# Optimization experiments

Measured on AMD Instinct MI355X. Metric: run time of the kernel, lower is better.

The kernel has to match this reference:

```python
"""Two-layer hybrid streaming encoder trunk, one inference step for two request groups.

Layer i uses token mixer (i mod 2): layer 0 = chunk-band attention with a learned
clipped relative-position bias (streaming Conformer / U2 style); layer 1 = multi-head
latent attention with low-rank compressed KV and a decoupled rotary key
(DeepSeek-V3 style). Each layer is one sub-layer:
  shift, scale, gate = split(silu(c) @ W_ada + b_ada)
  h = RMSNorm(x) * (1 + scale) + shift
  x = x + gate * W_out( mixer(h) * silu(z) )   with z a gate path from the mixer's input projection.
All token mixing is chunk-causal with CHUNK = 64 (a frame reads its whole chunk and earlier chunks).

Inputs:
  x_prompt        (BATCH, SEQ, D_MODEL)      first SEQ frames of new streams, positions 0..SEQ-1
  x_sample        (DEC_BATCH, DEC_SEQ, D_MODEL) next frames, positions PAST_LEN..PAST_LEN+DEC_SEQ-1
  cache_a_k/v     (N_LAYERS_A, DEC_BATCH, min(512, PAST_LEN), A_HEADS, A_HEAD_DIM)  newest band rows (k after QK-norm)
  cache_mla_ckv   (N_LAYERS_B, DEC_BATCH, PAST_LEN, KV_LORA)   normalised compressed KV latent
  cache_mla_krope (N_LAYERS_B, DEC_BATCH, PAST_LEN, B_ROPE)    normalised, rotated shared rotary key
  c_prompt (BATCH, D_MODEL), c_sample (DEC_BATCH, D_MODEL)     conditioning vectors
  then the weights.
Output tuple:
  (y_prompt     (BATCH, SEQ, D_MODEL),
   y_sample     (DEC_BATCH, DEC_SEQ, D_MODEL),
   new_a_k_prompt  (N_LAYERS_A, BATCH, min(512, SEQ), A_HEADS, A_HEAD_DIM),   last band rows left by the prompt
   new_a_v_prompt  (N_LAYERS_A, BATCH, min(512, SEQ), A_HEADS, A_HEAD_DIM),
   new_a_k_sample  (N_LAYERS_A, DEC_BATCH, DEC_SEQ, A_HEADS, A_HEAD_DIM),     new rows of the sample frames
   new_a_v_sample  (N_LAYERS_A, DEC_BATCH, DEC_SEQ, A_HEADS, A_HEAD_DIM),
   new_ckv_prompt  (N_LAYERS_B, BATCH, SEQ, KV_LORA),
   new_krope_prompt(N_LAYERS_B, BATCH, SEQ, B_ROPE),
   new_ckv_sample  (N_LAYERS_B, DEC_BATCH, DEC_SEQ, KV_LORA),
   new_krope_sample(N_LAYERS_B, DEC_BATCH, DEC_SEQ, B_ROPE))
"""
import jax, jax.numpy as jnp
from jax import lax

D_MODEL = 1024
BATCH = 32
SEQ = 2048
DEPTH = 2
DEC_BATCH = 8
DEC_SEQ = 32
PAST_LEN = 2048

CHUNK = 64
N_MIXERS = 2
N_LAYERS_A = (DEPTH + 1) // 2
N_LAYERS_B = DEPTH // 2
EPS = 1e-6
NEG_INF = -1e30

A_HEADS = 16
A_HEAD_DIM = D_MODEL // A_HEADS
A_BAND_CHUNKS = 8
A_WINDOW = A_BAND_CHUNKS * CHUNK
REL_CLIP = 128

B_HEADS = 16
B_NOPE = 64
B_ROPE = 32
B_VDIM = 64
KV_LORA = 256
Q_LORA = 384
B_IN = Q_LORA + KV_LORA + B_ROPE + B_HEADS * B_VDIM
ROPE_THETA = 10000.0
Q_BLOCK = 128


def rms_norm(x, g):
    xf = x.astype(jnp.float32)
    y = xf * lax.rsqrt(jnp.mean(xf * xf, axis=-1, keepdims=True) + EPS)
    return (y * g.astype(jnp.float32)).astype(x.dtype)


def ada_norm(x, c, g, w_ada, b_ada):
    mod = jax.nn.silu(c) @ w_ada + b_ada
    shift, scale, gate = jnp.split(mod[:, None, :], 3, axis=-1)
    return rms_norm(x, g) * (1 + scale) + shift, gate


def rotary(x, pos):
    half = x.shape[-1] // 2
    inv = ROPE_THETA ** (-jnp.arange(half, dtype=jnp.float32) / half)
    ang = pos.astype(jnp.float32)[:, None] * inv[None, :]
    cos = jnp.cos(ang)[:, None, :]
    sin = jnp.sin(ang)[:, None, :]
    xf = x.astype(jnp.float32)
    x1, x2 = xf[..., :half], xf[..., half:]
    return jnp.concatenate([x1 * cos - x2 * sin, x2 * cos + x1 * sin], -1).astype(x.dtype)


def chunk_mask(qpos, kpos, n_prev):
    qc = (qpos // CHUNK)[:, None]
    kc = (kpos // CHUNK)[None, :]
    m = (kc <= qc) & (kpos[None, :] >= 0)
    if n_prev is not None:
        m = m & (kc >= qc - n_prev)
    return m


def rel_bias(table, qpos, kpos):
    rel = jnp.clip(qpos[:, None] - kpos[None, :], -REL_CLIP, REL_CLIP) + REL_CLIP
    return table[:, rel].astype(jnp.float32)


def attend(q, k, v, bias, mask, scale):
    s = jnp.einsum('bqhd,bkhd->bhqk', q, k).astype(jnp.float32) * scale
    if bias is not None:
        s = s + bias[None]
    s = jnp.where(mask[None, None], s, NEG_INF)
    p = jax.nn.softmax(s, axis=-1).astype(v.dtype)
    return jnp.einsum('bhqk,bkhd->bqhd', p, v)


def a_project(h, w_in, g_q, g_k):
    B, L, _ = h.shape
    q, k, v, z = jnp.split(h @ w_in, 4, axis=-1)
    q = rms_norm(q.reshape(B, L, A_HEADS, A_HEAD_DIM), g_q)
    k = rms_norm(k.reshape(B, L, A_HEADS, A_HEAD_DIM), g_k)
    v = v.reshape(B, L, A_HEADS, A_HEAD_DIM)
    return q, k, v, z


def a_prompt(h, w_in, g_q, g_k, table, w_out):
    B, S, _ = h.shape
    q, k, v, z = a_project(h, w_in, g_q, g_k)
    n_chunks = S // CHUNK
    pad = A_WINDOW
    band = A_WINDOW + CHUNK
    kp = jnp.pad(k, ((0, 0), (pad, 0), (0, 0), (0, 0)))
    vp = jnp.pad(v, ((0, 0), (pad, 0), (0, 0), (0, 0)))
    qc = q.reshape(B, n_chunks, CHUNK, A_HEADS, A_HEAD_DIM).transpose(1, 0, 2, 3, 4)
    q_off = jnp.arange(CHUNK, dtype=jnp.int32)
    k_off = jnp.arange(band, dtype=jnp.int32)
    scale = A_HEAD_DIM ** -0.5

    def one_chunk(args):
        ci, qi = args
        start = ci * CHUNK
        kb = lax.dynamic_slice_in_dim(kp, start, band, axis=1)
        vb = lax.dynamic_slice_in_dim(vp, start, band, axis=1)
        qpos = start + q_off
        kpos = start - pad + k_off
        return attend(qi, kb, vb, rel_bias(table, qpos, kpos),
                      chunk_mask(qpos, kpos, A_BAND_CHUNKS), scale)

    o = lax.map(one_chunk, (jnp.arange(n_chunks, dtype=jnp.int32), qc))
    o = o.transpose(1, 0, 2, 3, 4).reshape(B, S, A_HEADS * A_HEAD_DIM)
    y = (o * jax.nn.silu(z)) @ w_out
    rows = min(A_WINDOW, S)
    return y, k[:, S - rows:], v[:, S - rows:]


def a_sample(h, cache_k, cache_v, w_in, g_q, g_k, table, w_out):
    B, T, _ = h.shape
    q, k, v, z = a_project(h, w_in, g_q, g_k)
    n_cache = cache_k.shape[1]
    kk = jnp.concatenate([cache_k, k], axis=1)
    vv = jnp.concatenate([cache_v, v], axis=1)
    qpos = PAST_LEN + jnp.arange(T, dtype=jnp.int32)
    kpos = jnp.concatenate([PAST_LEN - n_cache + jnp.arange(n_cache, dtype=jnp.int32), qpos])
    o = attend(q, kk, vv, rel_bias(table, qpos, kpos),
               chunk_mask(qpos, kpos, A_BAND_CHUNKS), A_HEAD_DIM ** -0.5)
    y = (o.reshape(B, T, A_HEADS * A_HEAD_DIM) * jax.nn.silu(z)) @ w_out
    return y, k, v


def mla_inputs(h, pos, w_in, g_cq, w_uq, g_ckv, g_qn, g_qr, g_kr):
    B, L, _ = h.shape
    c_q, c_kv, k_r, z = jnp.split(h @ w_in, [Q_LORA, Q_LORA + KV_LORA, Q_LORA + KV_LORA + B_ROPE], axis=-1)
    q = (rms_norm(c_q, g_cq) @ w_uq).reshape(B, L, B_HEADS, B_NOPE + B_ROPE)
    q = jnp.concatenate([rms_norm(q[..., :B_NOPE], g_qn),
                         rotary(rms_norm(q[..., B_NOPE:], g_qr), pos)], axis=-1)
    c_kv = rms_norm(c_kv, g_ckv)
    k_r = rotary(rms_norm(k_r, g_kr)[:, :, None, :], pos)[:, :, 0, :]
    return q, c_kv, k_r, z


def mla_keys(c_kv, k_r, w_ukv, g_kn):
    B, L, _ = c_kv.shape
    kv = (c_kv @ w_ukv).reshape(B, L, B_HEADS, B_NOPE + B_VDIM)
    k = jnp.concatenate([rms_norm(kv[..., :B_NOPE], g_kn),
                         jnp.broadcast_to(k_r[:, :, None, :], (B, L, B_HEADS, B_ROPE))], axis=-1)
    return k, kv[..., B_NOPE:]


def b_prompt(h, w_in, g_cq, w_uq, g_ckv, w_ukv, g_qn, g_qr, g_kn, g_kr, w_out):
    B, S, _ = h.shape
    pos = jnp.arange(S, dtype=jnp.int32)
    q, c_kv, k_r, z = mla_inputs(h, pos, w_in, g_cq, w_uq, g_ckv, g_qn, g_qr, g_kr)
    k, v = mla_keys(c_kv, k_r, w_ukv, g_kn)
    n_blocks = S // Q_BLOCK
    qb = q.reshape(B, n_blocks, Q_BLOCK, B_HEADS, B_NOPE + B_ROPE).transpose(1, 0, 2, 3, 4)
    q_off = jnp.arange(Q_BLOCK, dtype=jnp.int32)
    scale = (B_NOPE + B_ROPE) ** -0.5

    def one_block(args):
        bi, qi = args
        qpos = bi * Q_BLOCK + q_off
        return attend(qi, k, v, None, chunk_mask(qpos, pos, None), scale)

    o = lax.map(one_block, (jnp.arange(n_blocks, dtype=jnp.int32), qb))
    o = o.transpose(1, 0, 2, 3, 4).reshape(B, S, B_HEADS * B_VDIM)
    y = (o * jax.nn.silu(z)) @ w_out
    return y, c_kv, k_r


def b_sample(h, cache_ckv, cache_kr, w_in, g_cq, w_uq, g_ckv, w_ukv, g_qn, g_qr, g_kn, g_kr, w_out):
    B, T, _ = h.shape
    qpos = PAST_LEN + jnp.arange(T, dtype=jnp.int32)
    q, c_kv, k_r, z = mla_inputs(h, qpos, w_in, g_cq, w_uq, g_ckv, g_qn, g_qr, g_kr)
    k, v = mla_keys(jnp.concatenate([cache_ckv, c_kv], axis=1),
                    jnp.concatenate([cache_kr, k_r], axis=1), w_ukv, g_kn)
    kpos = jnp.arange(PAST_LEN + T, dtype=jnp.int32)
    o = attend(q, k, v, None, chunk_mask(qpos, kpos, None), (B_NOPE + B_ROPE) ** -0.5)
    y = (o.reshape(B, T, B_HEADS * B_VDIM) * jax.nn.silu(z)) @ w_out
    return y, c_kv, k_r


def setup_inputs(seed: int = 0) -> dict:
    key = jax.random.key(seed)
    ks = jax.random.split(key, 32)
    f32 = jnp.float32

    def nrm(k, shape, s):
        return jax.random.normal(k, shape, f32) * s

    def gain(k, shape):
        return 1.0 + 0.02 * jax.random.normal(k, shape, f32)

    a_cache = min(A_WINDOW, PAST_LEN)
    D = D_MODEL
    return {
        "x_prompt": nrm(ks[0], (BATCH, SEQ, D), 1.0),
        "x_sample": nrm(ks[1], (DEC_BATCH, DEC_SEQ, D), 1.0),
        "cache_a_k": nrm(ks[2], (N_LAYERS_A, DEC_BATCH, a_cache, A_HEADS, A_HEAD_DIM), 1.0),
        "cache_a_v": nrm(ks[3], (N_LAYERS_A, DEC_BATCH, a_cache, A_HEADS, A_HEAD_DIM), 1.0),
        "cache_mla_ckv": nrm(ks[4], (N_LAYERS_B, DEC_BATCH, PAST_LEN, KV_LORA), 1.0),
        "cache_mla_krope": nrm(ks[5], (N_LAYERS_B, DEC_BATCH, PAST_LEN, B_ROPE), 1.0),
        "c_prompt": nrm(ks[6], (BATCH, D), 1.0),
        "c_sample": nrm(ks[7], (DEC_BATCH, D), 1.0),
        "norm_g": gain(ks[8], (DEPTH, D)),
        "ada_w": nrm(ks[9], (DEPTH, D, 3 * D), 0.5 * D ** -0.5),
        "ada_b": nrm(ks[10], (DEPTH, 3 * D), 0.02),
        "a_w_in": nrm(ks[11], (N_LAYERS_A, D, 4 * D), D ** -0.5),
        "a_g_q": gain(ks[12], (N_LAYERS_A, A_HEAD_DIM)),
        "a_g_k": gain(ks[13], (N_LAYERS_A, A_HEAD_DIM)),
        "a_rel_bias": nrm(ks[14], (N_LAYERS_A, A_HEADS, 2 * REL_CLIP + 1), 0.5),
        "a_w_out": nrm(ks[15], (N_LAYERS_A, D, D), D ** -0.5),
        "b_w_in": nrm(ks[16], (N_LAYERS_B, D, B_IN), D ** -0.5),
        "b_g_cq": gain(ks[17], (N_LAYERS_B, Q_LORA)),
        "b_w_uq": nrm(ks[18], (N_LAYERS_B, Q_LORA, B_HEADS * (B_NOPE + B_ROPE)), Q_LORA ** -0.5),
        "b_g_ckv": gain(ks[19], (N_LAYERS_B, KV_LORA)),
        "b_w_ukv": nrm(ks[20], (N_LAYERS_B, KV_LORA, B_HEADS * (B_NOPE + B_VDIM)), KV_LORA ** -0.5),
        "b_g_qn": gain(ks[21], (N_LAYERS_B, B_NOPE)),
        "b_g_qr": gain(ks[22], (N_LAYERS_B, B_ROPE)),
        "b_g_kn": gain(ks[23], (N_LAYERS_B, B_NOPE)),
        "b_g_kr": gain(ks[24], (N_LAYERS_B, B_ROPE)),
        "b_w_out": nrm(ks[25], (N_LAYERS_B, B_HEADS * B_VDIM, D), (B_HEADS * B_VDIM) ** -0.5),
    }


def reference(x_prompt, x_sample, cache_a_k, cache_a_v, cache_mla_ckv, cache_mla_krope,
              c_prompt, c_sample, norm_g, ada_w, ada_b,
              a_w_in, a_g_q, a_g_k, a_rel_bias, a_w_out,
              b_w_in, b_g_cq, b_w_uq, b_g_ckv, b_w_ukv, b_g_qn, b_g_qr, b_g_kn, b_g_kr, b_w_out):
    y_p, y_s = x_prompt, x_sample
    akp, avp, aks, avs = [], [], [], []
    bcp, brp, bcs, brs = [], [], [], []
    for i in range(DEPTH):
        j = i // N_MIXERS
        h_p, gate_p = ada_norm(y_p, c_prompt, norm_g[i], ada_w[i], ada_b[i])
        h_s, gate_s = ada_norm(y_s, c_sample, norm_g[i], ada_w[i], ada_b[i])
        if i % N_MIXERS == 0:
            out_p, k_new_p, v_new_p = a_prompt(h_p, a_w_in[j], a_g_q[j], a_g_k[j], a_rel_bias[j], a_w_out[j])
            out_s, k_new_s, v_new_s = a_sample(h_s, cache_a_k[j], cache_a_v[j], a_w_in[j], a_g_q[j],
                                               a_g_k[j], a_rel_bias[j], a_w_out[j])
            akp.append(k_new_p); avp.append(v_new_p); aks.append(k_new_s); avs.append(v_new_s)
        else:
            out_p, ckv_p, kr_p = b_prompt(h_p, b_w_in[j], b_g_cq[j], b_w_uq[j], b_g_ckv[j], b_w_ukv[j],
                                          b_g_qn[j], b_g_qr[j], b_g_kn[j], b_g_kr[j], b_w_out[j])
            out_s, ckv_s, kr_s = b_sample(h_s, cache_mla_ckv[j], cache_mla_krope[j], b_w_in[j], b_g_cq[j],
                                          b_w_uq[j], b_g_ckv[j], b_w_ukv[j], b_g_qn[j], b_g_qr[j],
                                          b_g_kn[j], b_g_kr[j], b_w_out[j])
            bcp.append(ckv_p); brp.append(kr_p); bcs.append(ckv_s); brs.append(kr_s)
        y_p = y_p + gate_p * out_p
        y_s = y_s + gate_s * out_s
    return (y_p, y_s,
            jnp.stack(akp), jnp.stack(avp), jnp.stack(aks), jnp.stack(avs),
            jnp.stack(bcp), jnp.stack(brp), jnp.stack(bcs), jnp.stack(brs))
```

## Files before the change

kernel.hip:

```cpp
#include <hip/hip_runtime.h>
#include <hip/hip_cooperative_groups.h>
#include <cstdio>
#include <cstdint>
namespace cg = cooperative_groups;
#ifndef MULTI_LAUNCH
#define MULTI_LAUNCH 0
#endif
constexpr int DMODEL = 1024, NBP = 32, SEQ = 2048, NBS = 8, TS = 32;
constexpr int MP = NBP * SEQ;
constexpr int M1 = MP + NBS * TS;
constexpr int SA_STRIDE = 576;
constexpr int RA = MP + NBS * SA_STRIDE;
constexpr int SB_STRIDE = 2112;
constexpr int R2 = MP + NBS * SB_STRIDE;
constexpr float EPSN = 1e-6f;
constexpr float LOG2E = 1.4426950408889634f;
constexpr float QSCALE_A = 0.125f * LOG2E;
constexpr float QSCALE_B = 0.10206207261596575f * LOG2E;
namespace pg8 {
#define PG8_LAS __attribute__((address_space(3)))
typedef unsigned short bf16_t;
typedef short bf16x8 __attribute__((ext_vector_type(8)));
typedef float f32x4 __attribute__((ext_vector_type(4)));
typedef unsigned u32x4 __attribute__((ext_vector_type(4)));
constexpr int BM = 256, BK = 64, HALF = 128, HTB = HALF * BK * 2  , STAGE_BYTES = 8 * HTB, NXCD = 8, WGM = 8;

__host__ __device__ __forceinline__ int lds_byte(int r, int c) { const int st = (r >> 4) * 2 + (c >> 5), rr = r & 15, cc = c & 31, ob = rr * 64 + cc * 2; return st * 1024 + (ob ^ (((ob >> 9) & 1) << 5)); }
__host__ __device__ __forceinline__ void stage_rc(int b, int& R, int& C) { const int st = b / 1024, sb = b % 1024, swz = sb ^ (((sb >> 9) & 1) << 5); R = (st >> 1) * 16 + swz / 64; C = (st & 1) * 32 + (swz % 64) / 2; }
__host__ __device__ __forceinline__ int perm32(int rho) { const int n = rho >> 4, i = rho & 15; return 8 * (i >> 2) + 4 * n + (i & 3); }

struct Unit { int pm, pn; };
struct Gemm { const bf16_t* A; const bf16_t* Bt; int M, N, K; };

struct StaticOrder {
    int nM, nN, nwg, G, c;
    __host__ __device__ void init(int M, int N, int G_, int c_) { nM = M / BM; nN = N / BM; nwg = nM * nN; G = G_; c = c_; }
    __host__ __device__ bool next(int i, Unit& u) const {
        const long L = (long)i * G + c; if (L >= nwg) return false;
        int wgid = (int)L; { const int q = nwg / NXCD, r = nwg % NXCD, xcd = wgid % NXCD, off = wgid / NXCD; wgid = (xcd < r ? xcd * (q + 1) : r * (q + 1) + (xcd - r) * q) + off; }
        const int nig = WGM * nN, gid = wgid / nig, fm = gid * WGM, gsz = (nM - fm) < WGM ? (nM - fm) : WGM;
        u.pm = fm + ((wgid % nig) % gsz); u.pn = (wgid % nig) / gsz; return true;
    }
    __device__ __forceinline__ void a_ready(const Unit&) const {}
    __device__ __forceinline__ void done(const Unit&) const {}
};

__device__ __forceinline__ unsigned cvt_pk_bf16(float lo, float hi) { unsigned r; asm volatile("v_cvt_pk_bf16_f32 %0, %1, %2" : "=v"(r) : "v"(lo), "v"(hi)); return r; }
template <class Epi, class Sched, bool ALIGN_EPI = false, bool SP2 = false>
__device__ __forceinline__ void gemm_phase(PG8_LAS unsigned char* lds, const Gemm g, const Sched& S, const Epi& E) {
    const int tid = threadIdx.x, wid = __builtin_amdgcn_readfirstlane(tid >> 6), lane = tid & 63, wr = wid >> 2, wc = wid & 3, fr = lane & 15, fq = lane >> 4;
    const int K = g.K, nt = K / BK;
    unsigned voffA[2], voffB[2];
#pragma unroll
    for (int i = 0; i < 2; ++i) { int R, C; stage_rc(tid * 16 + i * 8192, R, C); const int Rb = Epi::PERM ? ((R & ~31) + perm32(R & 31)) : R;
        voffA[i] = (unsigned)(R * K + C) * 2u; voffB[i] = (unsigned)(Rb * K + C) * 2u; }
    const size_t kstep = (size_t)(BK * 2);
    const size_t hstep = (size_t)HALF * K * 2;
    const size_t tstep = 2 * hstep;
    const unsigned ldsw = (unsigned)wid * 1024u;
    const int aoff = lds_byte(wr * 64 + fr, fq * 8), boff = lds_byte(wc * 32 + fr, fq * 8);
#define PG8_SA(b, h) (((b) * 2 + (h)) * HTB)
#define PG8_SB(b, h) ((4 + (b) * 2 + (h)) * HTB)
#define PG8_STAGE(bufoff, gbase, voff) do { _Pragma("unroll") for (int _i = 0; _i < 2; ++_i) \
        __builtin_amdgcn_global_load_lds((const unsigned*)((const char*)(gbase) + (voff)[_i]), (PG8_LAS unsigned*)(lds + (bufoff) + ldsw + _i * 8192), 16, 0, 0); } while (0)
#define PG8_LDA(dst, b, h) do { _Pragma("unroll") for (int m = 0; m < 4; ++m) _Pragma("unroll") for (int k = 0; k < 2; ++k) dst[m][k] = *(const PG8_LAS bf16x8*)(lds + PG8_SA(b, h) + aoff + m * 2048 + k * 1024); } while (0)
#define PG8_LDB(dst, b, h) do { _Pragma("unroll") for (int n = 0; n < 2; ++n) _Pragma("unroll") for (int k = 0; k < 2; ++k) dst[n][k] = *(const PG8_LAS bf16x8*)(lds + PG8_SB(b, h) + boff + n * 2048 + k * 1024); } while (0)
#define PG8_MMA(ai, bj, At, Bt) do { __builtin_amdgcn_s_setprio(1); _Pragma("unroll") for (int m = 0; m < 4; ++m) _Pragma("unroll") for (int n = 0; n < 2; ++n) _Pragma("unroll") for (int k = 0; k < 2; ++k) \
        acc[ai][bj][m][n] = __builtin_amdgcn_mfma_f32_16x16x32_bf16(Bt[n][k], At[m][k], acc[ai][bj][m][n], 0, 0, 0); __builtin_amdgcn_s_setprio(0); } while (0)
#define PG8_WAIT_V(n) asm volatile("s_waitcnt vmcnt(" #n ")" ::: "memory")
#define PG8_WAIT_L(n) asm volatile("s_waitcnt lgkmcnt(" #n ")" ::: "memory")
#define PG8_BAR __builtin_amdgcn_s_barrier()
#define PG8_SCHED __builtin_amdgcn_sched_barrier(0)
    Unit cur, nxt; int ui = 0;
    if (!S.next(0, cur)) return;
    f32x4 acc[2][2][4][2];
#pragma unroll
    for (int a = 0; a < 2; ++a)
#pragma unroll
        for (int b = 0; b < 2; ++b)
#pragma unroll
            for (int m = 0; m < 4; ++m)
#pragma unroll
                for (int n = 0; n < 2; ++n) acc[a][b][m][n] = (f32x4){0.f, 0.f, 0.f, 0.f};
    bf16x8 At[4][2], B0[2][2], B1[2][2];
    const char* cA = (const char*)g.A + (size_t)cur.pm * tstep; const char* cB = (const char*)g.Bt + (size_t)cur.pn * tstep;
    S.a_ready(cur);
    if constexpr (SP2) {
        PG8_STAGE(PG8_SB(0, 0), cB, voffB); PG8_STAGE(PG8_SB(0, 1), cB + hstep, voffB); PG8_STAGE(PG8_SA(0, 0), cA, voffA); PG8_STAGE(PG8_SA(0, 1), cA + hstep, voffA);
        if (wr == 1) PG8_BAR;
        PG8_WAIT_V(2); PG8_BAR;
        PG8_STAGE(PG8_SB(1, 0), cB + kstep, voffB); PG8_STAGE(PG8_SA(1, 0), cA + kstep, voffA); PG8_STAGE(PG8_SB(1, 1), cB + hstep + kstep, voffB);
        PG8_WAIT_V(6); PG8_BAR;
    } else {
        PG8_STAGE(PG8_SB(0, 0), cB, voffB); PG8_STAGE(PG8_SA(0, 0), cA, voffA); PG8_STAGE(PG8_SB(0, 1), cB + hstep, voffB); PG8_STAGE(PG8_SA(0, 1), cA + hstep, voffA);
        if (wr == 1) PG8_BAR;
        PG8_WAIT_V(4); PG8_BAR;
        PG8_STAGE(PG8_SB(1, 0), cB + kstep, voffB); PG8_STAGE(PG8_SA(1, 0), cA + kstep, voffA); PG8_STAGE(PG8_SB(1, 1), cB + hstep + kstep, voffB);
        PG8_WAIT_V(6); PG8_BAR;
    }
    for (;;) {
        const bool has_next = S.next(ui + 1, nxt);
        const char* nA = has_next ? (const char*)g.A + (size_t)nxt.pm * tstep : cA; const char* nB = has_next ? (const char*)g.Bt + (size_t)nxt.pn * tstep : cB;
        for (int t = 0; t < nt; t += 2) {
            const bool last = (t == nt - 2);
            const char* a1 = cA + (size_t)(t + 1) * kstep;
            const char* a2 = last ? nA : cA + (size_t)(t + 2) * kstep; const char* b2 = last ? nB : cB + (size_t)(t + 2) * kstep;
            const char* a3 = a2 + kstep; const char* b3 = b2 + kstep;
            if (last && has_next) S.a_ready(nxt);
            if constexpr (SP2) {
            PG8_LDB(B0, 0, 0); PG8_LDB(B1, 0, 1); PG8_SCHED; PG8_LDA(At, 0, 0); PG8_STAGE(PG8_SA(1, 1), a1 + hstep, voffA);
            PG8_WAIT_V(8); PG8_WAIT_L(0); PG8_BAR; PG8_MMA(0, 0, At, B0); PG8_MMA(0, 1, At, B1); PG8_BAR; PG8_SCHED;
            PG8_LDA(At, 0, 1); PG8_STAGE(PG8_SB(0, 0), b2, voffB); PG8_STAGE(PG8_SB(0, 1), b2 + hstep, voffB); PG8_STAGE(PG8_SA(0, 0), a2, voffA);
            PG8_WAIT_V(8); PG8_WAIT_L(0); PG8_BAR; PG8_MMA(1, 0, At, B0); PG8_MMA(1, 1, At, B1); PG8_BAR; PG8_SCHED;
            PG8_LDB(B0, 1, 0); PG8_LDB(B1, 1, 1); PG8_SCHED; PG8_LDA(At, 1, 0); PG8_STAGE(PG8_SA(0, 1), a2 + hstep, voffA);
            PG8_WAIT_V(8); PG8_WAIT_L(0); PG8_BAR; PG8_MMA(0, 0, At, B0); PG8_MMA(0, 1, At, B1); PG8_BAR; PG8_SCHED;
            PG8_LDA(At, 1, 1); PG8_STAGE(PG8_SB(1, 0), b3, voffB); PG8_STAGE(PG8_SB(1, 1), b3 + hstep, voffB); PG8_STAGE(PG8_SA(1, 0), a3, voffA);
            PG8_WAIT_V(8); PG8_WAIT_L(0); PG8_BAR; PG8_MMA(1, 0, At, B0); PG8_MMA(1, 1, At, B1); PG8_BAR; PG8_SCHED;
            } else {
            PG8_LDB(B0, 0, 0); PG8_SCHED; PG8_LDA(At, 0, 0); PG8_STAGE(PG8_SA(1, 1), a1 + hstep, voffA);
            PG8_WAIT_L(8); PG8_BAR; PG8_WAIT_L(0); PG8_MMA(0, 0, At, B0); PG8_BAR; PG8_SCHED;
            PG8_LDB(B1, 0, 1); PG8_STAGE(PG8_SB(0, 0), b2, voffB);
            PG8_BAR; PG8_WAIT_L(0); PG8_MMA(0, 1, At, B1); PG8_BAR;
            PG8_LDA(At, 0, 1); PG8_STAGE(PG8_SA(0, 0), a2, voffA);
            PG8_BAR; PG8_WAIT_L(0); PG8_MMA(1, 0, At, B0); PG8_BAR; PG8_SCHED;
            PG8_STAGE(PG8_SB(0, 1), b2 + hstep, voffB);
            PG8_WAIT_V(6); PG8_BAR; PG8_MMA(1, 1, At, B1); PG8_BAR;
            PG8_LDB(B0, 1, 0); PG8_SCHED; PG8_LDA(At, 1, 0); PG8_STAGE(PG8_SA(0, 1), a2 + hstep, voffA);
            PG8_WAIT_L(8); PG8_BAR; PG8_WAIT_L(0); PG8_MMA(0, 0, At, B0); PG8_BAR; PG8_SCHED;
            PG8_LDB(B1, 1, 1); PG8_STAGE(PG8_SB(1, 0), b3, voffB);
            PG8_BAR; PG8_WAIT_L(0); PG8_MMA(0, 1, At, B1); PG8_BAR;
            PG8_LDA(At, 1, 1); PG8_STAGE(PG8_SA(1, 0), a3, voffA);
            PG8_BAR; PG8_WAIT_L(0); PG8_MMA(1, 0, At, B0); PG8_BAR; PG8_SCHED;
            PG8_STAGE(PG8_SB(1, 1), b3 + hstep, voffB);
            PG8_WAIT_V(6); PG8_BAR; PG8_MMA(1, 1, At, B1); PG8_BAR;
            }
        }
        if constexpr (ALIGN_EPI) { if (wr == 0) PG8_BAR; }
        if constexpr (!Epi::AFTER_DRAIN) { E(acc, cur, wr, wc, fr, fq); S.done(cur); }
        if (!has_next) break;
#pragma unroll
        for (int a = 0; a < 2; ++a)
#pragma unroll
            for (int b = 0; b < 2; ++b)
#pragma unroll
                for (int m = 0; m < 4; ++m)
#pragma unroll
                    for (int n = 0; n < 2; ++n) acc[a][b][m][n] = (f32x4){0.f, 0.f, 0.f, 0.f};
        cur = nxt; cA = nA; cB = nB; ++ui;
        if constexpr (ALIGN_EPI) { if (wr == 1) PG8_BAR; }
    }
    PG8_WAIT_V(0);
    if constexpr (!ALIGN_EPI) { if (wr == 0) PG8_BAR; }
    PG8_BAR;
    if constexpr (Epi::AFTER_DRAIN) { E.fused(acc, cur, wr, wc, fr, fq, lds, wid, lane); S.done(cur); }
#undef PG8_SA
#undef PG8_SB
#undef PG8_STAGE
#undef PG8_LDA
#undef PG8_LDB
#undef PG8_MMA
#undef PG8_WAIT_V
#undef PG8_WAIT_L
#undef PG8_BAR
#undef PG8_SCHED
}
typedef unsigned u32x2 __attribute__((ext_vector_type(2)));
typedef float f32x2 __attribute__((ext_vector_type(2)));
typedef __bf16 bf16x2_t __attribute__((ext_vector_type(2)));
__device__ __forceinline__ unsigned pkbf(float lo, float hi) { f32x2 v = {lo, hi}; bf16x2_t b = __builtin_convertvector(v, bf16x2_t); return __builtin_bit_cast(unsigned, b); }
__device__ __forceinline__ u32x2 pk4(f32x4 v) { u32x2 r; r.x = pkbf(v[0], v[1]); r.y = pkbf(v[2], v[3]); return r; }
__device__ __forceinline__ float silu_f(float v) { return v * __builtin_amdgcn_rcpf(1.f + __expf(-v)); }
__device__ __forceinline__ f32x4 silu4(f32x4 v) { f32x4 o; o[0] = silu_f(v[0]); o[1] = silu_f(v[1]); o[2] = silu_f(v[2]); o[3] = silu_f(v[3]); return o; }
__device__ __forceinline__ float ssq4(f32x4 v) { return (v[0] * v[0] + v[1] * v[1]) + (v[2] * v[2] + v[3] * v[3]); }
__device__ __forceinline__ float red_fq(float s) { s += __shfl_xor(s, 16); s += __shfl_xor(s, 32); return s; }

struct EpiAin {
    static constexpr bool PERM = false, AFTER_DRAIN = false;
    bf16_t *Q, *K, *V, *Z; const float *gq, *gk; float *okp, *ovp, *oks, *ovs;
    __device__ __forceinline__ void operator()(const f32x4 (&acc)[2][2][4][2], const Unit& u, int wr, int wc, int fr, int fq) const {
        const int sec = u.pn >> 2, head = (u.pn & 3) * 4 + wc, cb = head * 64 + 4 * fq;
        f32x4 g[2][2];
#pragma unroll
        for (int bj = 0; bj < 2; ++bj)
#pragma unroll
            for (int n = 0; n < 2; ++n) g[bj][n] = (sec < 2) ? *(const f32x4*)((sec == 0 ? gq : gk) + 32 * bj + 16 * n + 4 * fq) : (f32x4){1.f, 1.f, 1.f, 1.f};
#pragma unroll
        for (int ai = 0; ai < 2; ++ai)
#pragma unroll
            for (int m = 0; m < 4; ++m) {
                const int row = u.pm * BM + ai * HALF + wr * 64 + m * 16 + fr;
                f32x4 v[2][2];
#pragma unroll
                for (int bj = 0; bj < 2; ++bj)
#pragma unroll
                    for (int n = 0; n < 2; ++n) v[bj][n] = acc[ai][bj][m][n];
                if (sec < 2) {
                    float s = (ssq4(v[0][0]) + ssq4(v[0][1])) + (ssq4(v[1][0]) + ssq4(v[1][1]));
                    s = red_fq(s);
                    const float r = rsqrtf(s * (1.f / 64.f) + EPSN) * (sec == 0 ? QSCALE_A : 1.f);
#pragma unroll
                    for (int bj = 0; bj < 2; ++bj)
#pragma unroll
                        for (int n = 0; n < 2; ++n) v[bj][n] = v[bj][n] * g[bj][n] * r;
                } else if (sec == 3) {
#pragma unroll
                    for (int bj = 0; bj < 2; ++bj)
#pragma unroll
                        for (int n = 0; n < 2; ++n) v[bj][n] = silu4(v[bj][n]);
                }
                if (sec == 0 || sec == 3) {
                    bf16_t* d = (sec == 0 ? Q : Z) + (size_t)row * 1024 + cb;
#pragma unroll
                    for (int bj = 0; bj < 2; ++bj)
#pragma unroll
                        for (int n = 0; n < 2; ++n) *(u32x2*)(d + 32 * bj + 16 * n) = pk4(v[bj][n]);
                } else {
                    size_t drow; float* of = nullptr;
                    if (row < MP) { drow = (size_t)row; const int pos = row & (SEQ - 1); if (pos >= SEQ - 512) of = (sec == 1 ? okp : ovp) + ((size_t)((row >> 11) * 512 + pos - (SEQ - 512))) * 1024; }
                    else { const int rs = row - MP; drow = (size_t)MP + (size_t)(rs >> 5) * SA_STRIDE + 512 + (rs & 31); of = (sec == 1 ? oks : ovs) + (size_t)rs * 1024; }
                    bf16_t* d = (sec == 1 ? K : V) + drow * 1024 + cb;
#pragma unroll
                    for (int bj = 0; bj < 2; ++bj)
#pragma unroll
                        for (int n = 0; n < 2; ++n) { *(u32x2*)(d + 32 * bj + 16 * n) = pk4(v[bj][n]); if (of) *(f32x4*)(of + cb + 32 * bj + 16 * n) = v[bj][n]; }
                }
                asm volatile("" ::: "memory");
            }
    }
};
struct EpiRes {
    static constexpr bool PERM = false, AFTER_DRAIN = false;
    const float *xp, *xs; float *yp, *ys; const float* gate;
    bf16_t* YG; const float* G1; float* ssq;
    __device__ __forceinline__ void operator()(const f32x4 (&acc)[2][2][4][2], const Unit& u, int wr, int wc, int fr, int fq) const {
        const int cb = u.pn * 256 + wc * 64 + 4 * fq;
#pragma unroll
        for (int ai = 0; ai < 2; ++ai)
#pragma unroll
            for (int m = 0; m < 4; ++m) {
                const int row = u.pm * BM + ai * HALF + wr * 64 + m * 16 + fr;
                const float* xi; float* yo; int bb;
                if (row < MP) { xi = xp + (size_t)row * 1024; yo = yp + (size_t)row * 1024; bb = row >> 11; }
                else { const int rs = row - MP; xi = xs + (size_t)rs * 1024; yo = ys + (size_t)rs * 1024; bb = NBP + (rs >> 5); }
                const float* gp = gate + (size_t)bb * 3072;
                float sq = 0.f;
#pragma unroll
                for (int bj = 0; bj < 2; ++bj)
#pragma unroll
                    for (int n = 0; n < 2; ++n) { const int c = cb + 32 * bj + 16 * n; const f32x4 o = *(const f32x4*)(xi + c) + *(const f32x4*)(gp + c) * acc[ai][bj][m][n]; *(f32x4*)(yo + c) = o;
                        if (YG) { sq += ssq4(o); *(u32x2*)(YG + (size_t)row * 1024 + c) = pk4(o * *(const f32x4*)(G1 + (size_t)bb * 1024 + c)); } }
                if (YG) { sq = red_fq(sq); if (fq == 0) atomicAdd(ssq + row, sq); }
                asm volatile("" ::: "memory");
            }
    }
};
struct EpiBin {
    static constexpr bool PERM = false, AFTER_DRAIN = false;
    bf16_t* Z; float* RAW; const float* ssq; const float* SW;
    __device__ __forceinline__ void operator()(const f32x4 (&acc)[2][2][4][2], const Unit& u, int wr, int wc, int fr, int fq) const {
        const int cb = u.pn * 256 + wc * 64 + 4 * fq;
#pragma unroll
        for (int ai = 0; ai < 2; ++ai)
#pragma unroll
            for (int m = 0; m < 4; ++m) {
                const int row = u.pm * BM + ai * HALF + wr * 64 + m * 16 + fr;
                const int bb = row < MP ? (row >> 11) : NBP + ((row - MP) >> 5);
                const float r = rsqrtf(ssq[row] * (1.f / 1024.f) + EPSN);
                const float* sw = SW + (size_t)bb * 1792;
#pragma unroll
                for (int bj = 0; bj < 2; ++bj)
#pragma unroll
                    for (int n = 0; n < 2; ++n) { const int c = cb + 32 * bj + 16 * n;
                        const f32x4 v = acc[ai][bj][m][n] * r + *(const f32x4*)(sw + c);
                        if (u.pn < 4) *(u32x2*)(Z + (size_t)row * 1024 + c) = pk4(silu4(v));
                        else *(f32x4*)(RAW + (size_t)row * 768 + (c - 1024)) = v; }
                asm volatile("" ::: "memory");
            }
    }
};
struct EpiUq {
    static constexpr bool PERM = false, AFTER_DRAIN = false;
    bf16_t* Q; const float *gqn, *gqr, *CS;
    __device__ __forceinline__ void operator()(const f32x4 (&acc)[2][2][4][2], const Unit& u, int wr, int wc, int fr, int fq) const {
        if (u.pn < 4) {
            const int head = u.pn * 4 + wc;
#pragma unroll
            for (int ai = 0; ai < 2; ++ai)
#pragma unroll
                for (int m = 0; m < 4; ++m) {
                    const int row = u.pm * BM + ai * HALF + wr * 64 + m * 16 + fr;
                    float s = (ssq4(acc[ai][0][m][0]) + ssq4(acc[ai][0][m][1])) + (ssq4(acc[ai][1][m][0]) + ssq4(acc[ai][1][m][1]));
                    s = red_fq(s);
                    const float r = rsqrtf(s * (1.f / 64.f) + EPSN) * QSCALE_B;
                    bf16_t* d = Q + (size_t)row * 1536 + head * 96 + 4 * fq;
#pragma unroll
                    for (int bj = 0; bj < 2; ++bj)
#pragma unroll
                        for (int n = 0; n < 2; ++n) *(u32x2*)(d + 32 * bj + 16 * n) = pk4(acc[ai][bj][m][n] * *(const f32x4*)(gqn + 32 * bj + 16 * n + 4 * fq) * r);
                    asm volatile("" ::: "memory");
                }
        } else {
#pragma unroll
            for (int ai = 0; ai < 2; ++ai)
#pragma unroll
                for (int m = 0; m < 4; ++m) {
                    const int row = u.pm * BM + ai * HALF + wr * 64 + m * 16 + fr;
                    const int pos = row < MP ? (row & (SEQ - 1)) : SEQ + ((row - MP) & 31);
#pragma unroll
                    for (int bj = 0; bj < 2; ++bj) {
                        const int hr = (u.pn - 4) * 8 + wc * 2 + bj;
                        float s = ssq4(acc[ai][bj][m][0]) + ssq4(acc[ai][bj][m][1]);
                        s = red_fq(s);
                        const float r = rsqrtf(s * (1.f / 32.f) + EPSN);
                        const f32x4 x1 = acc[ai][bj][m][0] * *(const f32x4*)(gqr + 4 * fq) * r, x2 = acc[ai][bj][m][1] * *(const f32x4*)(gqr + 16 + 4 * fq) * r;
                        const f32x4 cs = *(const f32x4*)(CS + pos * 32 + 4 * fq), sn = *(const f32x4*)(CS + pos * 32 + 16 + 4 * fq);
                        bf16_t* d = Q + (size_t)row * 1536 + hr * 96 + 64 + 4 * fq;
                        *(u32x2*)d = pk4((x1 * cs - x2 * sn) * QSCALE_B); *(u32x2*)(d + 16) = pk4((x2 * cs + x1 * sn) * QSCALE_B);
                        asm volatile("" ::: "memory");
                    }
                }
        }
    }
};
struct EpiUkv {
    static constexpr bool PERM = false, AFTER_DRAIN = false;
    bf16_t *KN, *VB; const float* gkn;
    __device__ __forceinline__ void operator()(const f32x4 (&acc)[2][2][4][2], const Unit& u, int wr, int wc, int fr, int fq) const {
        const bool isk = u.pn < 4; const int head = (u.pn & 3) * 4 + wc;
#pragma unroll
        for (int ai = 0; ai < 2; ++ai)
#pragma unroll
            for (int m = 0; m < 4; ++m) {
                const int row = u.pm * BM + ai * HALF + wr * 64 + m * 16 + fr;
                float r = 1.f;
                if (isk) { float s = (ssq4(acc[ai][0][m][0]) + ssq4(acc[ai][0][m][1])) + (ssq4(acc[ai][1][m][0]) + ssq4(acc[ai][1][m][1])); s = red_fq(s); r = rsqrtf(s * (1.f / 64.f) + EPSN); }
                bf16_t* d = (isk ? KN : VB) + (size_t)row * 1024 + head * 64 + 4 * fq;
#pragma unroll
                for (int bj = 0; bj < 2; ++bj)
#pragma unroll
                    for (int n = 0; n < 2; ++n) { const f32x4 gg = isk ? *(const f32x4*)(gkn + 32 * bj + 16 * n + 4 * fq) : (f32x4){1.f, 1.f, 1.f, 1.f}; *(u32x2*)(d + 32 * bj + 16 * n) = pk4(acc[ai][bj][m][n] * gg * r); }
                asm volatile("" ::: "memory");
            }
    }
};
}
namespace at {
#define ALAS __attribute__((address_space(3)))
typedef unsigned short bf16_t;
typedef short bf16x8 __attribute__((ext_vector_type(8)));
typedef short s16x4 __attribute__((ext_vector_type(4)));
typedef float f32x16 __attribute__((ext_vector_type(16)));
typedef float f32x4 __attribute__((ext_vector_type(4)));
typedef unsigned u32x4 __attribute__((ext_vector_type(4)));
typedef unsigned u32x2 __attribute__((ext_vector_type(2)));
constexpr int KROW = 144, VROW = 144, RROW = 80;
constexpr int KBUF = 64 * KROW, VBUF = 64 * VROW, RBUF = 64 * RROW, STAGE = KBUF + VBUF + RBUF;
constexpr int NSTAGE = 2, TBL_OFF = NSTAGE * STAGE, LDS_BYTES = TBL_OFF + 1280;
struct AttnUnit { int qrow0, nq, krow0, nt, lastvalid, head, c0, tf; };
__device__ __forceinline__ int crow(int r, int hi) { return (r & 3) + 8 * (r >> 2) + 4 * hi; }

template <bool MLA>
__device__ __forceinline__ void attn_unit(ALAS unsigned char* lds, const AttnUnit u, const bf16_t* __restrict__ Q, const bf16_t* __restrict__ Kn, const bf16_t* __restrict__ Kr,
                                          const bf16_t* __restrict__ V, const bf16_t* __restrict__ Z, bf16_t* __restrict__ U, const float* __restrict__ tbl) {
    const int tid = threadIdx.x, lane = tid & 63, wid = __builtin_amdgcn_readfirstlane(tid >> 6), l32 = lane & 31, hi = lane >> 5;
    const int ci = wid >> 1, qh = wid & 1;
    const bool active = ci * 64 + qh * 32 < u.nq;
    const int cq = u.c0 + ci;
    constexpr int QS = MLA ? 1536 : 1024, HS = MLA ? 96 : 64, ND0 = MLA ? 6 : 4;
    constexpr float THR = 8.f;
    ALAS float* tb = (ALAS float*)(lds + TBL_OFF);
    if (!MLA) { if (tid < 320) tb[tid] = tid < 257 ? (tbl[(size_t)u.head * 257 + tid] - tbl[(size_t)u.head * 257 + 256]) * LOG2E : 0.f; }
    const int qrow = u.qrow0 + (active ? ci * 64 + qh * 32 : 0) + l32;
    bf16x8 qf[ND0];
#pragma unroll
    for (int d0 = 0; d0 < ND0; ++d0) qf[d0] = *(const bf16x8*)(Q + (size_t)qrow * QS + u.head * HS + d0 * 16 + hi * 8);
    const char* kbase = (const char*)(Kn + (size_t)u.krow0 * 1024 + u.head * 64);
    const char* vbase = (const char*)(V + (size_t)u.krow0 * 1024 + u.head * 64);
    const char* rbase = MLA ? (const char*)(Kr + (size_t)u.krow0 * 32) : nullptr;
    const unsigned koff = (unsigned)(((tid >> 3) * 1024 + (tid & 7) * 8) * 2);
    const int vkvq = (tid & 3) + 4 * ((tid >> 6) & 3), vdq = (tid >> 2) & 15;
    const unsigned voff = (unsigned)(((vkvq * 4) * 1024 + vdq * 4) * 2);
    const int vpos8 = (vkvq & ~3) + ((vkvq & 1) << 1) + ((vkvq >> 1) & 1);
    const unsigned roff = (unsigned)(((((tid - 256) >> 2) & 63) * 32 + (tid & 3) * 8) * 2);
    u32x4 kreg[1]; u32x2 vreg[1][4]; u32x4 rreg[1];
#define AT_GLOAD(ti, sx) do { const int tl_ = (ti) < u.nt ? (ti) : u.nt - 1; \
        kreg[sx] = *(const u32x4*)(kbase + (size_t)tl_ * 131072 + koff); \
        if (tid < 256) { const char* vb_ = vbase + (size_t)tl_ * 131072; \
            vreg[sx][0] = *(const u32x2*)(vb_ + voff); vreg[sx][1] = *(const u32x2*)(vb_ + voff + 2048); vreg[sx][2] = *(const u32x2*)(vb_ + 4096 + voff); vreg[sx][3] = *(const u32x2*)(vb_ + 4096 + voff + 2048); } \
        else if (MLA) { rreg[sx] = *(const u32x4*)(rbase + (size_t)tl_ * 4096 + roff); } } while (0)
#define AT_SWRITE(st, sx) do { ALAS unsigned char* sb_ = lds + (st) * STAGE; \
        *(ALAS u32x4*)(sb_ + (tid >> 3) * KROW + (tid & 7) * 16) = kreg[sx]; \
        if (tid < 256) { \
            _Pragma("unroll") for (int jj_ = 0; jj_ < 4; ++jj_) { const int d_ = 4 * vdq + jj_; u32x2 o_; \
                const unsigned sel_ = (jj_ & 1) ? 0x07060302u : 0x05040100u; \
                if (jj_ < 2) { o_.x = __builtin_amdgcn_perm(vreg[sx][1].x, vreg[sx][0].x, sel_); o_.y = __builtin_amdgcn_perm(vreg[sx][3].x, vreg[sx][2].x, sel_); } \
                else         { o_.x = __builtin_amdgcn_perm(vreg[sx][1].y, vreg[sx][0].y, sel_); o_.y = __builtin_amdgcn_perm(vreg[sx][3].y, vreg[sx][2].y, sel_); } \
                *(ALAS u32x2*)(sb_ + KBUF + d_ * VROW + vpos8 * 8) = o_; } } \
        else if (MLA) { const int t2_ = tid - 256; *(ALAS u32x4*)(sb_ + KBUF + VBUF + (t2_ >> 2) * RROW + (t2_ & 3) * 16) = rreg[sx]; } } while (0)
    float mref = 0.f;
    bool first = true;
    f32x16 negm = f32x16{}; asm volatile("" : "+v"(negm));
    f32x16 o0 = f32x16{}, o1 = f32x16{}, o2 = f32x16{};
    u32x4 onesw; { const unsigned v1 = (l32 == 0 || l32 == 4) ? 0x3f803f80u : 0u; onesw = (u32x4){v1, v1, v1, v1}; }
    const bf16x8 onesf = __builtin_bit_cast(bf16x8, onesw);
    f32x16 p[2];
    const int tgl = (qh * 32 + l32 + 128 - 4 * hi) * 4;
#define AT_QK(t, sg) do { const int kc_ = u.tf + (t); ALAS unsigned char* sb_ = lds + (sg) * STAGE; ALAS unsigned char* kb_ = sb_ + l32 * KROW + hi * 16; \
        bool near_ = false; \
        if (!MLA) { near_ = cq - kc_ < 3; \
            if (near_) { ALAS unsigned char* tp_ = (ALAS unsigned char*)tb + tgl + 256 * (cq - kc_); \
                _Pragma("unroll") for (int blk = 0; blk < 2; ++blk) _Pragma("unroll") for (int r = 0; r < 16; ++r) p[blk][r] = *(const ALAS float*)(tp_ - 4 * (32 * blk + (r & 3) + 8 * (r >> 2))) - mref; } } \
        bf16x8 ka_[4], kb2_[4]; ALAS unsigned char* rb_ = sb_ + KBUF + VBUF + l32 * RROW + hi * 16; \
        _Pragma("unroll") for (int d0 = 0; d0 < 4; ++d0) ka_[d0] = *(const ALAS bf16x8*)(kb_ + d0 * 32); \
        _Pragma("unroll") for (int d0 = 0; d0 < 4; ++d0) kb2_[d0] = *(const ALAS bf16x8*)(kb_ + 32 * KROW + d0 * 32); \
        __builtin_amdgcn_sched_barrier(0); \
        if (near_) p[0] = __builtin_amdgcn_mfma_f32_32x32x16_bf16(ka_[0], qf[0], p[0], 0, 0, 0); else p[0] = __builtin_amdgcn_mfma_f32_32x32x16_bf16(ka_[0], qf[0], negm, 0, 0, 0); \
        _Pragma("unroll") for (int d0 = 1; d0 < 4; ++d0) p[0] = __builtin_amdgcn_mfma_f32_32x32x16_bf16(ka_[d0], qf[d0], p[0], 0, 0, 0); \
        if (MLA) { __builtin_amdgcn_sched_barrier(0); ka_[0] = *(const ALAS bf16x8*)(rb_); ka_[1] = *(const ALAS bf16x8*)(rb_ + 32); ka_[2] = *(const ALAS bf16x8*)(rb_ + 32 * RROW); ka_[3] = *(const ALAS bf16x8*)(rb_ + 32 * RROW + 32); __builtin_amdgcn_sched_barrier(0); } \
        if (near_) p[1] = __builtin_amdgcn_mfma_f32_32x32x16_bf16(kb2_[0], qf[0], p[1], 0, 0, 0); else p[1] = __builtin_amdgcn_mfma_f32_32x32x16_bf16(kb2_[0], qf[0], negm, 0, 0, 0); \
        _Pragma("unroll") for (int d0 = 1; d0 < 4; ++d0) p[1] = __builtin_amdgcn_mfma_f32_32x32x16_bf16(kb2_[d0], qf[d0], p[1], 0, 0, 0); \
        if (MLA) { p[0] = __builtin_amdgcn_mfma_f32_32x32x16_bf16(ka_[0], qf[4], p[0], 0, 0, 0); p[1] = __builtin_amdgcn_mfma_f32_32x32x16_bf16(ka_[2], qf[4], p[1], 0, 0, 0); \
                   p[0] = __builtin_amdgcn_mfma_f32_32x32x16_bf16(ka_[1], qf[ND0 - 1], p[0], 0, 0, 0); p[1] = __builtin_amdgcn_mfma_f32_32x32x16_bf16(ka_[3], qf[ND0 - 1], p[1], 0, 0, 0); } \
        if ((t) == u.nt - 1 && u.lastvalid < 64) { _Pragma("unroll") for (int r = 0; r < 16; ++r) p[1][r] = -__builtin_inff(); } } while (0)
#define AT_SMPV(t, sg) do { ALAS unsigned char* vb_ = lds + (sg) * STAGE + KBUF + l32 * VROW + hi * 16; \
        bf16x8 vf_[2][4]; \
        _Pragma("unroll") for (int dblk = 0; dblk < 2; ++dblk) _Pragma("unroll") for (int j = 0; j < 4; ++j) vf_[dblk][j] = *(const ALAS bf16x8*)(vb_ + dblk * 32 * VROW + j * 32); \
        __builtin_amdgcn_sched_barrier(0); \
        float rm = p[0][0]; \
        _Pragma("unroll") for (int r = 1; r < 16; ++r) rm = fmaxf(rm, p[0][r]); \
        _Pragma("unroll") for (int r = 0; r < 16; ++r) rm = fmaxf(rm, p[1][r]); \
        rm = fmaxf(rm, __shfl_xor(rm, 32)); \
        if (first || __any(rm > THR)) { \
            const float dl = first ? rm : fmaxf(rm, 0.f); mref += dl; \
            _Pragma("unroll") for (int r = 0; r < 16; ++r) { p[0][r] -= dl; p[1][r] -= dl; } \
            _Pragma("unroll") for (int r = 0; r < 16; ++r) negm[r] = -mref; \
            asm volatile("" : "+v"(negm)); \
            if (!first) { const float al = __builtin_amdgcn_exp2f(-dl); o2[0] *= al; \
                _Pragma("unroll") for (int r = 0; r < 16; ++r) { o0[r] *= al; o1[r] *= al; } } \
            first = false; } \
        _Pragma("unroll") for (int blk = 0; blk < 2; ++blk) _Pragma("unroll") for (int r = 0; r < 16; ++r) p[blk][r] = __builtin_amdgcn_exp2f(p[blk][r]); \
        bf16x8 pk[4]; \
        _Pragma("unroll") for (int j = 0; j < 4; ++j) { u32x4 w; const int b = j >> 1, r0 = 8 * (j & 1); \
            w.x = pg8::pkbf(p[b][r0 + 0], p[b][r0 + 1]); w.y = pg8::pkbf(p[b][r0 + 2], p[b][r0 + 3]); w.z = pg8::pkbf(p[b][r0 + 4], p[b][r0 + 5]); w.w = pg8::pkbf(p[b][r0 + 6], p[b][r0 + 7]); \
            pk[j] = __builtin_bit_cast(bf16x8, w); } \
        _Pragma("unroll") for (int j = 0; j < 4; ++j) { \
            o0 = __builtin_amdgcn_mfma_f32_32x32x16_bf16(vf_[0][j], pk[j], o0, 0, 0, 0); \
            o1 = __builtin_amdgcn_mfma_f32_32x32x16_bf16(vf_[1][j], pk[j], o1, 0, 0, 0); \
            o2 = __builtin_amdgcn_mfma_f32_32x32x16_bf16(onesf, pk[j], o2, 0, 0, 0); } } while (0)
#define AT_TAKE(t) (active && (u.tf + (t)) <= cq && (MLA || (u.tf + (t)) >= cq - 8))
    AT_GLOAD(0, 0); AT_SWRITE(0, 0);
    __syncthreads();
    for (int ti = 0; ti < u.nt; ++ti) {
        const bool more = ti + 1 < u.nt;
        if (more) AT_GLOAD(ti + 1, 0);
        if (AT_TAKE(ti)) { AT_QK(ti, ti & 1); AT_SMPV(ti, ti & 1); }
        if (more) AT_SWRITE((ti + 1) & 1, 0);
        __syncthreads();
    }
#undef AT_QK
#undef AT_SMPV
#undef AT_TAKE
    if (active) {
        const float inv = 1.f / o2[0];
        const size_t ob = (size_t)qrow * 1024 + u.head * 64 + 4 * hi;
#pragma unroll
        for (int dblk = 0; dblk < 2; ++dblk)
#pragma unroll
            for (int g = 0; g < 4; ++g) {
                const u32x2 zz = *(const u32x2*)(Z + ob + 32 * dblk + 8 * g);
                const float z0 = __uint_as_float(zz.x << 16), z1 = __uint_as_float(zz.x & 0xffff0000u), z2 = __uint_as_float(zz.y << 16), z3 = __uint_as_float(zz.y & 0xffff0000u);
                const f32x16& o = dblk == 0 ? o0 : o1;
                u32x2 w; w.x = pg8::pkbf(o[4 * g + 0] * inv * z0, o[4 * g + 1] * inv * z1); w.y = pg8::pkbf(o[4 * g + 2] * inv * z2, o[4 * g + 3] * inv * z3);
                *(u32x2*)(U + ob + 32 * dblk + 8 * g) = w;
            }
    }
#undef AT_GLOAD
#undef AT_SWRITE
}
__device__ __forceinline__ bool prompt_unit(int k, int G, int bid, int& bh, int& qb) {
    if (G == 256) { if (k >= 16) return false; const int x = bid & 7, j = bid >> 3; bh = (4 * k + (j >> 3)) * 8 + x; qb = ((j & 7) + k) & 7; return true; }
    const int u = bid + k * G; if (u >= 4096) return false; bh = u >> 3; qb = u & 7; return true;
}
}
#define LAS __attribute__((address_space(3)))
typedef unsigned short bf16;
typedef unsigned v4u __attribute__((ext_vector_type(4)));
typedef unsigned v2u __attribute__((ext_vector_type(2)));
typedef float f32x4 __attribute__((ext_vector_type(4)));
constexpr size_t MiB = 1u << 20;
constexpr size_t WS_MOD = 0;
constexpr size_t MOD_BYTES = 2 * 40 * 3072 * 4;
constexpr size_t WS_BAR = 1 * MiB - 16384;
constexpr size_t WS_CS = 1 * MiB;
constexpr size_t WS_G1 = 2 * MiB;
constexpr size_t WS_SW = 2 * MiB + 256 * 1024;
constexpr size_t WS_SSQ = 3 * MiB;
constexpr size_t WS_W_AIN = 4 * MiB, WS_W_AOUT = 12 * MiB, WS_W_BIN = 14 * MiB, WS_W_UQ = 18 * MiB, WS_W_UKV = 20 * MiB, WS_W_BOUT = 22 * MiB;
constexpr size_t WS_H = 24 * MiB;
constexpr size_t WS_CKV = 153 * MiB;
constexpr size_t WS_KR = 194 * MiB;
constexpr size_t WS_X = 200 * MiB;
constexpr size_t WS_QA = WS_X, WS_KA = WS_X + 129 * MiB, WS_VA = WS_X + 267 * MiB, WS_ZA = WS_X + 405 * MiB;
constexpr size_t WS_YG = WS_ZA;
constexpr size_t WS_ZB = WS_X, WS_RAW = WS_X + 129 * MiB, WS_QB = WS_RAW, WS_CQ = WS_X + 322 * MiB, WS_KN = WS_X + 371 * MiB, WS_VB = WS_X + 532 * MiB;
constexpr size_t WS_END = WS_X + 694 * MiB;
static_assert((size_t)M1 * 1024 * 2 <= 129 * MiB && (size_t)RA * 1024 * 2 <= 138 * MiB && (size_t)M1 * 768 * 4 <= 193 * MiB && (size_t)M1 * 384 * 2 <= 49 * MiB && (size_t)R2 * 1024 * 2 <= 161 * MiB, "ws map");
static_assert((size_t)R2 * 256 * 2 <= 41 * MiB && (size_t)R2 * 32 * 2 <= 6 * MiB && WS_ZA + 129 * MiB <= WS_END && WS_VB + 161 * MiB <= WS_END && WS_END <= 1024 * MiB, "ws map");
constexpr size_t O_YP = 0, O_YS = 67108864, O_AKP = 67371008, O_AVP = 84148224, O_AKS = 100925440, O_AVS = 101187584, O_CKVP = 101449728, O_KRP = 118226944, O_CKVS = 120324096, O_KRS = 120389632;
constexpr int LDS_TOTAL = 147456, LDS_MISC = 131072 + 320;
static_assert(at::LDS_BYTES <= LDS_TOTAL && pg8::STAGE_BYTES <= LDS_TOTAL, "LDS");

__device__ __forceinline__ float wave_sum(float v) {
#pragma unroll
    for (int o = 1; o < 64; o <<= 1) v += __shfl_xor(v, o);
    return v;
}
__device__ __forceinline__ unsigned pk2(float lo, float hi) { return pg8::pkbf(lo, hi); }
__device__ __forceinline__ int src_col(int gemm, int g) {
    const int lc = ((g >> 3) * 8 + (g & 3) * 2 + ((g >> 2) & 1)) * 32;
    switch (gemm) {
    case 2: if (lc < 1024) return 672 + lc; if (lc < 1408) return lc - 1024; if (lc < 1664) return 384 + (lc - 1408); if (lc < 1696) return 640 + (lc - 1664); return -1;
    case 3: if (lc < 1024) return (lc >> 6) * 96 + (lc & 63); return ((lc - 1024) >> 5) * 96 + 64;
    case 4: if (lc < 1024) return (lc >> 6) * 128 + (lc & 63); return ((lc - 1024) >> 6) * 128 + 64 + (lc & 63);
    default: return lc;
    }
}
__device__ __forceinline__ void transpose_item(const float* W, int K, int Nsrc, int sc, bf16* WT, int g, int k0, LAS float* scr, int lane) {
#pragma unroll 8
    for (int i = 0; i < 32; ++i) { const int kk = 2 * i + (lane >> 5); scr[kk * 33 + (lane & 31)] = sc >= 0 ? W[(size_t)(k0 + kk) * Nsrc + sc + (lane & 31)] : 0.f; }
    asm volatile("s_waitcnt lgkmcnt(0)" ::: "memory");
    const int c = lane & 7;
#pragma unroll
    for (int j = 0; j < 4; ++j) { const int n = (lane >> 3) + 8 * j; const LAS float* s = scr + (8 * c) * 33 + n;
        v4u o; o.x = pk2(s[0 * 33], s[1 * 33]); o.y = pk2(s[2 * 33], s[3 * 33]); o.z = pk2(s[4 * 33], s[5 * 33]); o.w = pk2(s[6 * 33], s[7 * 33]);
        *(v4u*)(WT + (size_t)(32 * g + n) * K + k0 + 8 * c) = o; }
    asm volatile("s_waitcnt lgkmcnt(0)" ::: "memory");
}
__device__ __forceinline__ void cvt8(const float* s, bf16* d) { const f32x4 a = *(const f32x4*)s, b = *(const f32x4*)(s + 4); v4u o; o.x = pk2(a[0], a[1]); o.y = pk2(a[2], a[3]); o.z = pk2(b[0], b[1]); o.w = pk2(b[2], b[3]); *(v4u*)d = o; }

#define GAS __attribute__((address_space(1)))
#define RLX_AGENT __ATOMIC_RELAXED, __HIP_MEMORY_SCOPE_AGENT
#define XB_TMO      128
#define XB_XCNT(j)  (256  + 64 * (j))
#define XB_XSUB(j)  (1280 + 64 * (j))
#define XB_XGEN(j)  (2304 + 64 * (j))
#define XB_TOP      3328
#define XB_TOPGEN   3392
#define XCD_BAR_WORDS 3456
#define XB_SPIN_CAP (1u << 18)

__device__ __forceinline__ unsigned xb_ld(unsigned* p)              { return __hip_atomic_load(p, __ATOMIC_RELAXED, __HIP_MEMORY_SCOPE_AGENT); }
__device__ __forceinline__ unsigned xb_add(unsigned* p, unsigned v) { return __hip_atomic_fetch_add(p, v, __ATOMIC_RELAXED, __HIP_MEMORY_SCOPE_AGENT); }
__device__ __forceinline__ unsigned xb_xcc_id() { return (unsigned)__builtin_amdgcn_s_getreg((3 << 11) | 20) & 0xFu; }
#define XB_SPIN(cond, bar) do { unsigned _sp = 0; while (cond) { __builtin_amdgcn_s_sleep(1); \
    if ((++_sp & 255u) == 0u) { if (xb_ld(&(bar)[XB_TMO])) break; if (_sp > XB_SPIN_CAP) { atomicAdd(&(bar)[XB_TMO], 1u); break; } } } } while (0)

struct XcdBarrier {
    unsigned* bar; unsigned x;
    volatile LAS unsigned* st;
};

__device__ __forceinline__ XcdBarrier xcd_barrier_post(unsigned* bar, volatile LAS unsigned* st) {
    XcdBarrier b; b.bar = bar; b.x = xb_xcc_id(); b.st = st;
    if (threadIdx.x == 0) (void)xb_add(&bar[XB_XCNT(b.x)], 1u);
    return b;
}
__device__ __forceinline__ void xcd_barrier_complete(unsigned* bar, unsigned x, unsigned& nloc, unsigned& nx) {
    const unsigned G = gridDim.x * gridDim.y * gridDim.z;
    unsigned sum, cnt, mine, sp = 0u;
    for (;;) {
        sum = 0u; cnt = 0u; mine = 0u;
#pragma unroll
        for (unsigned j = 0; j < 16; ++j) { const unsigned c = xb_ld(&bar[XB_XCNT(j)]); sum += c; cnt += (c > 0u) ? 1u : 0u; mine = (j == x) ? c : mine; }
        if (sum == G) break;
        __builtin_amdgcn_s_sleep(1);
        if ((++sp & 255u) == 0u) { if (xb_ld(&bar[XB_TMO])) break; if (sp > XB_SPIN_CAP) { atomicAdd(&bar[XB_TMO], 1u); break; } }
    }
    nloc = mine > 0u ? mine : 1u; nx = cnt > 0u ? cnt : 1u;
}

__device__ __forceinline__ void xcd_barrier(const XcdBarrier& b) {
    asm volatile("s_waitcnt vmcnt(0)" ::: "memory");
    __syncthreads();
    if (threadIdx.x == 0) {
        unsigned* bar = b.bar;
        __builtin_amdgcn_s_waitcnt(0);
        unsigned nloc = b.st[0], nx = b.st[1];
        if (nloc == 0u) { xcd_barrier_complete(bar, b.x, nloc, nx); b.st[0] = nloc; b.st[1] = nx; }
        const unsigned old = xb_add(&bar[XB_XSUB(b.x)], 1u);
        const unsigned gen = old / nloc;
        if (old + 1u == (gen + 1u) * nloc) {
            __builtin_amdgcn_fence(__ATOMIC_RELEASE, "agent");
            asm volatile("s_waitcnt vmcnt(0)" ::: "memory");
            const unsigned og = xb_add(&bar[XB_TOP], 1u);
            const unsigned tg = og / nx;
            if (og + 1u == (tg + 1u) * nx) xb_add(&bar[XB_TOPGEN], 1u);
            else XB_SPIN(xb_ld(&bar[XB_TOPGEN]) == tg, bar);
            __builtin_amdgcn_fence(__ATOMIC_ACQUIRE, "agent");
            xb_add(&bar[XB_XGEN(b.x)], 1u);
            asm volatile("s_waitcnt vmcnt(0)" ::: "memory");
        } else {
            XB_SPIN(xb_ld(&bar[XB_XGEN(b.x)]) == gen, bar);
            __builtin_amdgcn_fence(__ATOMIC_ACQUIRE, "agent");
            asm volatile("s_waitcnt vmcnt(0)" ::: "memory");
        }
    }
    __syncthreads();
}

struct Args { const float* in[26]; float* out; unsigned char* ws; int ph_lo, ph_hi; };

__device__ __forceinline__ void adanorm_rows(const float* xp, const float* xs, const float* g, const float* mod, bf16* H, int gw, int NGW, int lane) {
    for (int grp = gw; grp < M1 / 4; grp += NGW) {
        const int row0 = grp * 4;
        const float* xr; int bb;
        if (row0 < MP) { xr = xp + (size_t)row0 * 1024; bb = row0 >> 11; } else { xr = xs + (size_t)(row0 - MP) * 1024; bb = NBP + ((row0 - MP) >> 5); }
        const float* md = mod + (size_t)bb * 3072;
        f32x4 v[4][4]; float s[4];
#pragma unroll
        for (int q = 0; q < 4; ++q) { s[q] = 0.f;
#pragma unroll
            for (int j = 0; j < 4; ++j) v[q][j] = *(const f32x4*)(xr + (size_t)q * 1024 + 4 * lane + 256 * j); }
#pragma unroll
        for (int q = 0; q < 4; ++q)
#pragma unroll
            for (int j = 0; j < 4; ++j) s[q] += pg8::ssq4(v[q][j]);
#pragma unroll
        for (int o = 1; o < 64; o <<= 1) {
#pragma unroll
            for (int q = 0; q < 4; ++q) s[q] += __shfl_xor(s[q], o); }
#pragma unroll
        for (int q = 0; q < 4; ++q) s[q] = rsqrtf(s[q] * (1.f / 1024.f) + EPSN);
#pragma unroll
        for (int j = 0; j < 4; ++j) { const int c = 4 * lane + 256 * j;
            const f32x4 gg = *(const f32x4*)(g + c) * (*(const f32x4*)(md + 1024 + c) + 1.f), sh = *(const f32x4*)(md + c);
#pragma unroll
            for (int q = 0; q < 4; ++q) { const f32x4 h = v[q][j] * s[q] * gg + sh;
                v2u o; o.x = pk2(h[0], h[1]); o.y = pk2(h[2], h[3]); *(v2u*)(H + (size_t)(row0 + q) * 1024 + c) = o; } }
    }
}

__global__ void __launch_bounds__(512, 2) hybrid_fwd(Args args) {
    extern __shared__ __attribute__((aligned(16))) unsigned char lds_raw[];
    LAS unsigned char* lds = (LAS unsigned char*)lds_raw;
    const int tid = threadIdx.x, lane = tid & 63, wave = __builtin_amdgcn_readfirstlane(tid >> 6);
    const int G = gridDim.x, bid = blockIdx.x;
    const int gw = bid * 8 + wave, NGW = G * 8;
    const int gt = bid * 512 + tid, NGT = G * 512;
    const int lo = args.ph_lo, hi = args.ph_hi;
    volatile LAS unsigned* MISC = (volatile LAS unsigned*)(lds + LDS_MISC);
    if (tid < 16) MISC[tid] = 0u;
    __syncthreads();
    XcdBarrier bar; bar.bar = nullptr; bar.x = 0; bar.st = nullptr;
    if (hi - lo > 1) bar = xcd_barrier_post((unsigned*)(args.ws + WS_BAR), MISC + 8);
#ifndef PHMASK
#define PHMASK 0x7ff
#endif
#ifndef PROBE_SYNC
#define PROBE_SYNC 0
#endif
#ifndef PROBE_REP
#define PROBE_REP 0
#endif
#define REP(k) for (int rep_ = 0; rep_ < 1 + ((PROBE_REP >> (k)) & 1); ++rep_)
#define IN(k) (((PHMASK >> (k)) & 1) && lo <= (k) && (k) < hi)
typedef const __attribute__((address_space(4))) Args* KArgs;
#define PHASE_ARGS() KArgs A = (KArgs)__builtin_amdgcn_kernarg_segment_ptr(); asm volatile("" : "+s"(A)); unsigned char* ws = A->ws; float* out = A->out; (void)ws; (void)out
#define WSP(T, off) ((T*)(ws + (off)))
#define SEAM(k) do { if (IN(k) && IN((k) + 1)) { if ((k) == 0) cg::this_grid().sync(); else xcd_barrier(bar); } } while (0)

    if (IN(0)) REP(0) {
        PHASE_ARGS();
        float* mod = WSP(float, WS_MOD); float* CS = WSP(float, WS_CS);
        bf16 *W_AIN = WSP(bf16, WS_W_AIN), *W_AOUT = WSP(bf16, WS_W_AOUT), *W_BIN = WSP(bf16, WS_W_BIN), *W_UQ = WSP(bf16, WS_W_UQ), *W_UKV = WSP(bf16, WS_W_UKV), *W_BOUT = WSP(bf16, WS_W_BOUT);
        bf16 *KA = WSP(bf16, WS_KA), *VA = WSP(bf16, WS_VA), *CKV = WSP(bf16, WS_CKV), *KR = WSP(bf16, WS_KR);
        {
            LAS float* scr = (LAS float*)(lds + wave * 10240);
            constexpr int I0 = 16 * 128, I1 = 16 * 32, I2 = 16 * 56, I3 = 6 * 48, I4 = 4 * 64, I5 = 16 * 32;
            for (int it = gw; it < I0 + I1 + I2 + I3 + I4 + I5; it += NGW) {
                int r = it;
                if (r < I0) { const int g = r % 128; transpose_item(A->in[11], 1024, 4096, src_col(0, g), W_AIN, g, (r / 128) * 64, scr, lane); continue; } r -= I0;
                if (r < I1) { const int g = r % 32; transpose_item(A->in[15], 1024, 1024, src_col(1, g), W_AOUT, g, (r / 32) * 64, scr, lane); continue; } r -= I1;
                if (r < I2) { const int g = r % 56; transpose_item(A->in[16], 1024, 1696, src_col(2, g), W_BIN, g, (r / 56) * 64, scr, lane); continue; } r -= I2;
                if (r < I3) { const int g = r % 48; transpose_item(A->in[18], 384, 1536, src_col(3, g), W_UQ, g, (r / 48) * 64, scr, lane); continue; } r -= I3;
                if (r < I4) { const int g = r % 64; transpose_item(A->in[20], 256, 2048, src_col(4, g), W_UKV, g, (r / 64) * 64, scr, lane); continue; } r -= I4;
                { const int g = r % 32; transpose_item(A->in[25], 1024, 1024, src_col(5, g), W_BOUT, g, (r / 32) * 64, scr, lane); }
            }
        }
        for (int it = bid; it < 2 * 48; it += G) {
            const int l = it / 48, jb = it % 48;
            LAS float* sl = (LAS float*)(lds + wave * 10240);
            float acc[40];
#pragma unroll
            for (int b = 0; b < 40; ++b) acc[b] = 0.f;
            for (int pass = 0; pass < 2; ++pass) {
                const int k0 = (wave + 8 * pass) * 64;
                for (int e = lane; e < 40 * 64; e += 64) { const int bb = e >> 6, k = e & 63; const float c = bb < NBP ? A->in[6][(size_t)bb * 1024 + k0 + k] : A->in[7][(size_t)(bb - NBP) * 1024 + k0 + k]; sl[e] = c / (1.f + __expf(-c)); }
                asm volatile("s_waitcnt lgkmcnt(0)" ::: "memory");
                const float* W = A->in[9] + (size_t)l * 1024 * 3072 + (size_t)k0 * 3072 + jb * 64 + lane;
                for (int k = 0; k < 64; k += 4) {
                    const float w0 = W[(size_t)k * 3072], w1 = W[(size_t)(k + 1) * 3072], w2 = W[(size_t)(k + 2) * 3072], w3 = W[(size_t)(k + 3) * 3072];
#pragma unroll
                    for (int b = 0; b < 40; ++b) { const f32x4 sv = *(const LAS f32x4*)(sl + b * 64 + k); acc[b] += (sv[0] * w0 + sv[1] * w1) + (sv[2] * w2 + sv[3] * w3); }
                }
                asm volatile("s_waitcnt lgkmcnt(0)" ::: "memory");
            }
            __syncthreads();
            LAS float* red = (LAS float*)lds;
#pragma unroll
            for (int b = 0; b < 40; ++b) red[(wave * 40 + b) * 64 + lane] = acc[b];
            __syncthreads();
            for (int e = tid; e < 40 * 64; e += 512) { const int b = e >> 6, j = e & 63; float sum = A->in[10][(size_t)l * 3072 + jb * 64 + j];
#pragma unroll
                for (int w = 0; w < 8; ++w) sum += red[(w * 40 + b) * 64 + j];
                mod[((size_t)l * 40 + b) * 3072 + jb * 64 + j] = sum; }
            __syncthreads();
        }
        for (int i = gt; i < NBS * SA_STRIDE * 128; i += NGT) {
            const int c8 = i & 127, rr = (i >> 7) % SA_STRIDE, bs = (i >> 7) / SA_STRIDE;
            const size_t d = ((size_t)MP + (size_t)bs * SA_STRIDE + rr) * 1024 + c8 * 8;
            if (rr < 512) { const size_t s = ((size_t)bs * 512 + rr) * 1024 + c8 * 8; cvt8(A->in[2] + s, KA + d); cvt8(A->in[3] + s, VA + d); }
            else if (rr >= 544) { *(v4u*)(KA + d) = (v4u){0, 0, 0, 0}; *(v4u*)(VA + d) = (v4u){0, 0, 0, 0}; }
        }
        for (int i = gt; i < NBS * SB_STRIDE * 32; i += NGT) {
            const int c8 = i & 31, rr = (i >> 5) % SB_STRIDE, bs = (i >> 5) / SB_STRIDE;
            const size_t d = ((size_t)MP + (size_t)bs * SB_STRIDE + rr) * 256 + c8 * 8;
            if (rr < 2048) cvt8(A->in[4] + ((size_t)bs * 2048 + rr) * 256 + c8 * 8, CKV + d);
            else if (rr >= 2080) *(v4u*)(CKV + d) = (v4u){0, 0, 0, 0};
        }
        for (int i = gt; i < NBS * SB_STRIDE * 4; i += NGT) {
            const int c8 = i & 3, rr = (i >> 2) % SB_STRIDE, bs = (i >> 2) / SB_STRIDE;
            const size_t d = ((size_t)MP + (size_t)bs * SB_STRIDE + rr) * 32 + c8 * 8;
            if (rr < 2048) cvt8(A->in[5] + ((size_t)bs * 2048 + rr) * 32 + c8 * 8, KR + d);
            else if (rr >= 2080) *(v4u*)(KR + d) = (v4u){0, 0, 0, 0};
        }
        { float* SSQ = WSP(float, WS_SSQ); for (int i = gt; i < M1; i += NGT) SSQ[i] = 0.f; }
        for (int i = gt; i < 2112 * 16; i += NGT) {
            const int pos = i >> 4, k = i & 15;
            const float inv = exp2f(-(float)k * (13.287712379549449f / 16.f));
            const float ang = (float)pos * inv;
            const double tr = (double)ang * 0.15915494309189535;
            const float fr = (float)(tr - floor(tr + 0.5));
            CS[pos * 32 + k] = __builtin_amdgcn_cosf(fr); CS[pos * 32 + 16 + k] = __builtin_amdgcn_sinf(fr);
        }
    }
    SEAM(0);
    if (IN(1)) REP(1) { PHASE_ARGS();
        const float* mod1 = WSP(float, WS_MOD) + 40 * 3072;
        {
            float* G1 = WSP(float, WS_G1); const float* g1 = A->in[8] + 1024;
            for (int i = gt; i < 40 * 1024; i += NGT) { const int bb = i >> 10, c = i & 1023; G1[i] = g1[c] * (1.f + mod1[(size_t)bb * 3072 + 1024 + c]); }
            float* SW = WSP(float, WS_SW); const bf16* WB = WSP(bf16, WS_W_BIN);
            for (int lc = gw; lc < 1792; lc += NGW) {
                const int lg = lc >> 5, pn = lg >> 3, rem = lg & 7, crow_ = (pn * 8 + (rem & 1) * 4 + (rem >> 1)) * 32 + (lc & 31);
                const v4u w0 = *(const v4u*)(WB + (size_t)crow_ * 1024 + 16 * lane), w1 = *(const v4u*)(WB + (size_t)crow_ * 1024 + 16 * lane + 8);
                float wf[16];
#pragma unroll
                for (int e = 0; e < 4; ++e) { wf[2 * e] = __uint_as_float(w0[e] << 16); wf[2 * e + 1] = __uint_as_float(w0[e] & 0xffff0000u); wf[8 + 2 * e] = __uint_as_float(w1[e] << 16); wf[8 + 2 * e + 1] = __uint_as_float(w1[e] & 0xffff0000u); }
                for (int bb = 0; bb < 40; ++bb) { const float* sh = mod1 + (size_t)bb * 3072 + 16 * lane; float a = 0.f;
#pragma unroll
                    for (int e = 0; e < 4; ++e) { const f32x4 x = *(const f32x4*)(sh + 4 * e); a += (x[0] * wf[4 * e] + x[1] * wf[4 * e + 1]) + (x[2] * wf[4 * e + 2] + x[3] * wf[4 * e + 3]); }
                    a = wave_sum(a); if (lane == 0) SW[(size_t)bb * 1792 + lc] = a; }
            }
        }
        adanorm_rows(A->in[0], A->in[1], A->in[8], WSP(float, WS_MOD), WSP(bf16, WS_H), gw, NGW, lane); }
    SEAM(1);
    if (IN(2)) REP(2) {
        PHASE_ARGS();
        int Kop = 1024; asm volatile("" : "+s"(Kop)); pg8::Gemm g{WSP(bf16, WS_H), WSP(bf16, WS_W_AIN), M1, 4096, Kop}; pg8::StaticOrder S; S.init(M1, 4096, G, bid);
        pg8::EpiAin E{WSP(bf16, WS_QA), WSP(bf16, WS_KA), WSP(bf16, WS_VA), WSP(bf16, WS_ZA), A->in[12], A->in[13], out + O_AKP, out + O_AVP, out + O_AKS, out + O_AVS};
        pg8::gemm_phase<pg8::EpiAin, pg8::StaticOrder, true, true>(lds, g, S, E);
    }
    SEAM(2);
    if (IN(3)) REP(3) {
        PHASE_ARGS();
        bf16 *QA = WSP(bf16, WS_QA), *KA = WSP(bf16, WS_KA), *VA = WSP(bf16, WS_VA), *ZA = WSP(bf16, WS_ZA), *H = WSP(bf16, WS_H); const float* tblp = A->in[14];
        __syncthreads();
        { int bh, qb;
          for (int k = 0; at::prompt_unit(k, G, bid, bh, qb); ++k) {
            at::AttnUnit a; const int b = bh >> 4, c0 = 4 * qb, tf = c0 > 8 ? c0 - 8 : 0;
            a.qrow0 = b * SEQ + 256 * qb; a.nq = 256; a.krow0 = b * SEQ + 64 * tf; a.nt = c0 + 3 - tf + 1; a.lastvalid = 64; a.head = bh & 15; a.c0 = c0; a.tf = tf;
            at::attn_unit<false>(lds, a, QA, KA, nullptr, VA, ZA, H, tblp);
          } }
        for (int s = bid; s < 128; s += G) {
            at::AttnUnit a; const int bs = s >> 4;
            a.qrow0 = MP + bs * TS; a.nq = 32; a.krow0 = MP + bs * SA_STRIDE; a.nt = 9; a.lastvalid = 32; a.head = s & 15; a.c0 = 8; a.tf = 0;
            at::attn_unit<false>(lds, a, QA, KA, nullptr, VA, ZA, H, tblp);
        }
    }
    SEAM(3);
    if (IN(4)) REP(4) {
        PHASE_ARGS();
        int Kop = 1024; asm volatile("" : "+s"(Kop)); pg8::Gemm g{WSP(bf16, WS_H), WSP(bf16, WS_W_AOUT), M1, 1024, Kop}; pg8::StaticOrder S; S.init(M1, 1024, G, bid);
        pg8::EpiRes E{A->in[0], A->in[1], out + O_YP, out + O_YS, WSP(float, WS_MOD) + 2048, WSP(bf16, WS_YG), WSP(float, WS_G1), WSP(float, WS_SSQ)};
        pg8::gemm_phase<pg8::EpiRes, pg8::StaticOrder, true, true>(lds, g, S, E);
    }
    if (IN(4) && IN(6)) { xcd_barrier(bar); }
    if (IN(6)) REP(6) {
        PHASE_ARGS();
        int Kop = 1024; asm volatile("" : "+s"(Kop)); pg8::Gemm g{WSP(bf16, WS_YG), WSP(bf16, WS_W_BIN), M1, 1792, Kop}; pg8::StaticOrder S; S.init(M1, 1792, G, bid);
        pg8::EpiBin E{WSP(bf16, WS_ZB), WSP(float, WS_RAW), WSP(float, WS_SSQ), WSP(float, WS_SW)};
        pg8::gemm_phase<pg8::EpiBin, pg8::StaticOrder, true, true>(lds, g, S, E);
    }
    SEAM(6);
    if (IN(7)) REP(7) {
        PHASE_ARGS();
        const float* RAW = WSP(float, WS_RAW); const float* CS = WSP(float, WS_CS); bf16 *CQ = WSP(bf16, WS_CQ), *CKV = WSP(bf16, WS_CKV), *KR = WSP(bf16, WS_KR);
        const float *gcq = A->in[17], *gckv = A->in[19], *gkr = A->in[24];
        for (int row = gw; row < M1; row += NGW) {
            const float* rw = RAW + (size_t)row * 768;
            int pos; size_t drow, orow;
            if (row < MP) { pos = row & (SEQ - 1); drow = (size_t)row; orow = (size_t)row; }
            else { const int rs = row - MP; pos = SEQ + (rs & 31); drow = (size_t)MP + (size_t)(rs >> 5) * SB_STRIDE + 2048 + (rs & 31); orow = (size_t)rs; }
            float* ockv = (row < MP ? out + O_CKVP : out + O_CKVS) + orow * 256;
            float* okr = (row < MP ? out + O_KRP : out + O_KRS) + orow * 32;
            float q[6]; float s = 0.f;
#pragma unroll
            for (int j = 0; j < 6; ++j) { q[j] = rw[lane + 64 * j]; s += q[j] * q[j]; }
            float r = rsqrtf(wave_sum(s) * (1.f / 384.f) + EPSN);
#pragma unroll
            for (int j = 0; j < 6; ++j) { const float v = q[j] * r * gcq[lane + 64 * j]; const unsigned b = pk2(v, 0.f); CQ[(size_t)row * 384 + lane + 64 * j] = (bf16)(b & 0xffffu); }
            const f32x4 kv = *(const f32x4*)(rw + 384 + 4 * lane);
            r = rsqrtf(wave_sum(pg8::ssq4(kv)) * (1.f / 256.f) + EPSN);
            const f32x4 kvn = kv * r * *(const f32x4*)(gckv + 4 * lane);
            *(f32x4*)(ockv + 4 * lane) = kvn;
            { v2u o; o.x = pk2(kvn[0], kvn[1]); o.y = pk2(kvn[2], kvn[3]); *(v2u*)(CKV + drow * 256 + 4 * lane) = o; }
            const float kr = lane < 32 ? rw[640 + lane] : 0.f;
            r = rsqrtf(wave_sum(kr * kr) * (1.f / 32.f) + EPSN);
            const float kn = kr * r * (lane < 32 ? gkr[lane] : 0.f);
            const float pr = __shfl_xor(kn, 16);
            const float cs = CS[pos * 32 + (lane & 15)], sn = CS[pos * 32 + 16 + (lane & 15)];
            const float ro = (lane & 16) ? (kn * cs + pr * sn) : (kn * cs - pr * sn);
            if (lane < 32) { okr[lane] = ro; const unsigned b = pk2(ro, 0.f); KR[drow * 32 + lane] = (bf16)(b & 0xffffu); }
        }
    }
    SEAM(7);
    if (IN(8)) REP(8) {
        { PHASE_ARGS(); int Kop = 384; asm volatile("" : "+s"(Kop)); pg8::Gemm g{WSP(bf16, WS_CQ), WSP(bf16, WS_W_UQ), M1, 1536, Kop}; pg8::StaticOrder S; S.init(M1, 1536, G, bid);
          pg8::EpiUq E{WSP(bf16, WS_QB), A->in[21], A->in[22], WSP(float, WS_CS)};
          pg8::gemm_phase<pg8::EpiUq, pg8::StaticOrder, true, true>(lds, g, S, E); }
        __syncthreads();
        { PHASE_ARGS(); int Kop = 256; asm volatile("" : "+s"(Kop)); pg8::Gemm g{WSP(bf16, WS_CKV), WSP(bf16, WS_W_UKV), R2, 2048, Kop}; pg8::StaticOrder S; S.init(R2, 2048, G, bid);
          pg8::EpiUkv E{WSP(bf16, WS_KN), WSP(bf16, WS_VB), A->in[23]};
          pg8::gemm_phase<pg8::EpiUkv, pg8::StaticOrder, true, true>(lds, g, S, E); }
    }
    SEAM(8);
    if (IN(9)) REP(9) {
        PHASE_ARGS();
        bf16 *QB = WSP(bf16, WS_QB), *KN = WSP(bf16, WS_KN), *KR = WSP(bf16, WS_KR), *VB = WSP(bf16, WS_VB), *ZB = WSP(bf16, WS_ZB), *H = WSP(bf16, WS_H);
        __syncthreads();
        { int bh, qb;
          for (int k = 0; at::prompt_unit(k, G, bid, bh, qb); ++k) {
            at::AttnUnit a; const int b = bh >> 4;
            a.qrow0 = b * SEQ + 256 * qb; a.nq = 256; a.krow0 = b * SEQ; a.nt = 4 * qb + 4; a.lastvalid = 64; a.head = bh & 15; a.c0 = 4 * qb; a.tf = 0;
            at::attn_unit<true>(lds, a, QB, KN, KR, VB, ZB, H, nullptr);
          } }
        for (int s = bid; s < 128; s += G) {
            at::AttnUnit a; const int bs = s >> 4;
            a.qrow0 = MP + bs * TS; a.nq = 32; a.krow0 = MP + bs * SB_STRIDE; a.nt = 33; a.lastvalid = 32; a.head = s & 15; a.c0 = 32; a.tf = 0;
            at::attn_unit<true>(lds, a, QB, KN, KR, VB, ZB, H, nullptr);
        }
    }
    SEAM(9);
    if (IN(10)) REP(10) {
        PHASE_ARGS();
        int Kop = 1024; asm volatile("" : "+s"(Kop)); pg8::Gemm g{WSP(bf16, WS_H), WSP(bf16, WS_W_BOUT), M1, 1024, Kop}; pg8::StaticOrder S; S.init(M1, 1024, G, bid);
        pg8::EpiRes E{out + O_YP, out + O_YS, out + O_YP, out + O_YS, WSP(float, WS_MOD) + 40 * 3072 + 2048, nullptr, nullptr, nullptr};
        pg8::gemm_phase<pg8::EpiRes, pg8::StaticOrder, true, true>(lds, g, S, E);
    }
#if PROBE_SYNC
    if (hi - lo > 1) { for (int q = 0; q < 18; ++q) cg::this_grid().sync(); }
#endif
#undef IN
#undef SEAM
}

constexpr int N_PHASES = 11;
extern "C" void kernel_launch(void* const* d_in, const int* in_sizes, int n_in, void* d_out, int out_size, void* d_ws, size_t ws_size, hipStream_t stream) {
    static int grid = 0;
    if (grid == 0) {
        if (n_in != 26 || ws_size < WS_END) { fprintf(stderr, "kernel_launch: unexpected inputs (n_in %d, ws %zu, need %zu)\n", n_in, ws_size, (size_t)WS_END); grid = -1; return; }
        int dev = 0, cus = 0, per_cu = 0;
        hipGetDevice(&dev); hipDeviceGetAttribute(&cus, hipDeviceAttributeMultiprocessorCount, dev);
        hipFuncSetAttribute((const void*)hybrid_fwd, hipFuncAttributeMaxDynamicSharedMemorySize, LDS_TOTAL);
        hipOccupancyMaxActiveBlocksPerMultiprocessor(&per_cu, (const void*)hybrid_fwd, 512, LDS_TOTAL);
        if (per_cu < 1) { fprintf(stderr, "kernel_launch: occupancy query says %d blocks per CU\n", per_cu); per_cu = 1; }
        (void)hipGetLastError();
        grid = cus * per_cu;
    }
    if (grid < 0) return;
    hipMemsetAsync((char*)d_ws + WS_BAR, 0, 16384, stream);
    Args a{};
    for (int i = 0; i < 26; ++i) a.in[i] = (const float*)d_in[i];
    a.out = (float*)d_out; a.ws = (unsigned char*)d_ws;
#if MULTI_LAUNCH
    for (int p = 0; p < N_PHASES; ++p) { a.ph_lo = p; a.ph_hi = p + 1; hipLaunchKernelGGL(hybrid_fwd, dim3(grid), dim3(512), LDS_TOTAL, stream, a); }
#else
    a.ph_lo = 0; a.ph_hi = N_PHASES;
    void* kargs[] = {&a};
    hipError_t e = hipLaunchCooperativeKernel((const void*)hybrid_fwd, dim3(grid), dim3(512), kargs, LDS_TOTAL, stream);
    if (e != hipSuccess) fprintf(stderr, "cooperative launch failed: %s (grid %d)\n", hipGetErrorString(e), grid);
#endif
}
```

Baseline: 3.163 ms.

## Fold MLA latent RMSNorm into in-projection epilogue and drop normalisation phase

Removes the separate row-wise normalisation phase and its grid barrier. The in-projection GEMM epilogue now writes the unnormalised, gamma-scaled compressed Q and KV latents directly as bf16 and accumulates per-row sum-of-squares atomically. The downstream up-projection epilogues apply the deferred RMS factor algebraically. The rope-key and fp32 cache outputs move to a work-queue loop after the UKV GEMM. Separately, attention drops the ones-vector MFMA used for the softmax row sum in favour of a scalar running sum, and interleaves the two QK MFMA chains. The cost is extra atomics, bf16 storage of unnormalised values, which is a precision risk, and a new queue counter whose reset is not visible in this code.

```diff
diff --git a/kernel.hip b/kernel.hip
--- a/kernel.hip
+++ b/kernel.hip
@@ -256,9 +256,10 @@
 };
 struct EpiBin {
     static constexpr bool PERM = false, AFTER_DRAIN = false;
-    bf16_t* Z; float* RAW; const float* ssq; const float* SW;
+    bf16_t* Z; bf16_t* CQ; bf16_t* CKV; float* RAW2; const float* ssq; const float* SW; const float* gcq; const float* gckv; float* ssqq; float* ssqkv;
     __device__ __forceinline__ void operator()(const f32x4 (&acc)[2][2][4][2], const Unit& u, int wr, int wc, int fr, int fq) const {
         const int cb = u.pn * 256 + wc * 64 + 4 * fq;
+        const int sidx = (u.pn - 4) * 4 + wc;
 #pragma unroll
         for (int ai = 0; ai < 2; ++ai)
 #pragma unroll
@@ -267,20 +268,46 @@
                 const int bb = row < MP ? (row >> 11) : NBP + ((row - MP) >> 5);
                 const float r = rsqrtf(ssq[row] * (1.f / 1024.f) + EPSN);
                 const float* sw = SW + (size_t)bb * 1792;
+                f32x4 v[2][2];
 #pragma unroll
                 for (int bj = 0; bj < 2; ++bj)
 #pragma unroll
-                    for (int n = 0; n < 2; ++n) { const int c = cb + 32 * bj + 16 * n;
-                        const f32x4 v = acc[ai][bj][m][n] * r + *(const f32x4*)(sw + c);
-                        if (u.pn < 4) *(u32x2*)(Z + (size_t)row * 1024 + c) = pk4(silu4(v));
-                        else *(f32x4*)(RAW + (size_t)row * 768 + (c - 1024)) = v; }
+                    for (int n = 0; n < 2; ++n) v[bj][n] = acc[ai][bj][m][n] * r + *(const f32x4*)(sw + cb + 32 * bj + 16 * n);
+                if (u.pn < 4) {
+#pragma unroll
+                    for (int bj = 0; bj < 2; ++bj)
+#pragma unroll
+                        for (int n = 0; n < 2; ++n) *(u32x2*)(Z + (size_t)row * 1024 + cb + 32 * bj + 16 * n) = pk4(silu4(v[bj][n]));
+                } else if (sidx < 10) {
+                    float sq = (ssq4(v[0][0]) + ssq4(v[0][1])) + (ssq4(v[1][0]) + ssq4(v[1][1]));
+                    sq = red_fq(sq);
+                    if (sidx < 6) {
+                        const int c0 = cb - 1024;
+                        if (fq == 0) atomicAdd(ssqq + row, sq);
+#pragma unroll
+                        for (int bj = 0; bj < 2; ++bj)
+#pragma unroll
+                            for (int n = 0; n < 2; ++n) { const int c = c0 + 32 * bj + 16 * n; *(u32x2*)(CQ + (size_t)row * 384 + c) = pk4(v[bj][n] * *(const f32x4*)(gcq + c)); }
+                    } else {
+                        const int c0 = cb - 1408;
+                        const size_t drow = row < MP ? (size_t)row : (size_t)MP + (size_t)((row - MP) >> 5) * SB_STRIDE + 2048 + ((row - MP) & 31);
+                        if (fq == 0) atomicAdd(ssqkv + row, sq);
+#pragma unroll
+                        for (int bj = 0; bj < 2; ++bj)
+#pragma unroll
+                            for (int n = 0; n < 2; ++n) { const int c = c0 + 32 * bj + 16 * n; *(u32x2*)(CKV + drow * 256 + c) = pk4(v[bj][n] * *(const f32x4*)(gckv + c)); *(f32x4*)(RAW2 + (size_t)row * 288 + c) = v[bj][n]; }
+                    }
+                } else if (sidx == 10) {
+#pragma unroll
+                    for (int n = 0; n < 2; ++n) *(f32x4*)(RAW2 + (size_t)row * 288 + 256 + 4 * fq + 16 * n) = v[0][n];
+                }
                 asm volatile("" ::: "memory");
             }
     }
 };
 struct EpiUq {
     static constexpr bool PERM = false, AFTER_DRAIN = false;
-    bf16_t* Q; const float *gqn, *gqr, *CS;
+    bf16_t* Q; const float *gqn, *gqr, *CS; const float* ssqq;
     __device__ __forceinline__ void operator()(const f32x4 (&acc)[2][2][4][2], const Unit& u, int wr, int wc, int fr, int fq) const {
         if (u.pn < 4) {
             const int head = u.pn * 4 + wc;
@@ -291,7 +318,8 @@
                     const int row = u.pm * BM + ai * HALF + wr * 64 + m * 16 + fr;
                     float s = (ssq4(acc[ai][0][m][0]) + ssq4(acc[ai][0][m][1])) + (ssq4(acc[ai][1][m][0]) + ssq4(acc[ai][1][m][1]));
                     s = red_fq(s);
-                    const float r = rsqrtf(s * (1.f / 64.f) + EPSN) * QSCALE_B;
+                    const float rq = rsqrtf(ssqq[row] * (1.f / 384.f) + EPSN);
+                    const float r = rsqrtf(s * rq * rq * (1.f / 64.f) + EPSN) * rq * QSCALE_B;
                     bf16_t* d = Q + (size_t)row * 1536 + head * 96 + 4 * fq;
 #pragma unroll
                     for (int bj = 0; bj < 2; ++bj)
@@ -306,12 +334,13 @@
                 for (int m = 0; m < 4; ++m) {
                     const int row = u.pm * BM + ai * HALF + wr * 64 + m * 16 + fr;
                     const int pos = row < MP ? (row & (SEQ - 1)) : SEQ + ((row - MP) & 31);
+                    const float rq = rsqrtf(ssqq[row] * (1.f / 384.f) + EPSN);
 #pragma unroll
                     for (int bj = 0; bj < 2; ++bj) {
                         const int hr = (u.pn - 4) * 8 + wc * 2 + bj;
                         float s = ssq4(acc[ai][bj][m][0]) + ssq4(acc[ai][bj][m][1]);
                         s = red_fq(s);
-                        const float r = rsqrtf(s * (1.f / 32.f) + EPSN);
+                        const float r = rsqrtf(s * rq * rq * (1.f / 32.f) + EPSN) * rq;
                         const f32x4 x1 = acc[ai][bj][m][0] * *(const f32x4*)(gqr + 4 * fq) * r, x2 = acc[ai][bj][m][1] * *(const f32x4*)(gqr + 16 + 4 * fq) * r;
                         const f32x4 cs = *(const f32x4*)(CS + pos * 32 + 4 * fq), sn = *(const f32x4*)(CS + pos * 32 + 16 + 4 * fq);
                         bf16_t* d = Q + (size_t)row * 1536 + hr * 96 + 64 + 4 * fq;
@@ -324,7 +353,7 @@
 };
 struct EpiUkv {
     static constexpr bool PERM = false, AFTER_DRAIN = false;
-    bf16_t *KN, *VB; const float* gkn;
+    bf16_t *KN, *VB; const float* gkn; const float* ssqkv;
     __device__ __forceinline__ void operator()(const f32x4 (&acc)[2][2][4][2], const Unit& u, int wr, int wc, int fr, int fq) const {
         const bool isk = u.pn < 4; const int head = (u.pn & 3) * 4 + wc;
 #pragma unroll
@@ -332,8 +361,11 @@
 #pragma unroll
             for (int m = 0; m < 4; ++m) {
                 const int row = u.pm * BM + ai * HALF + wr * 64 + m * 16 + fr;
-                float r = 1.f;
-                if (isk) { float s = (ssq4(acc[ai][0][m][0]) + ssq4(acc[ai][0][m][1])) + (ssq4(acc[ai][1][m][0]) + ssq4(acc[ai][1][m][1])); s = red_fq(s); r = rsqrtf(s * (1.f / 64.f) + EPSN); }
+                float rs = 1.f;
+                if (u.pm < MP / BM) rs = rsqrtf(ssqkv[row] * (1.f / 256.f) + EPSN);
+                else { const int q_ = row - MP, bs_ = q_ / SB_STRIDE, rr_ = q_ - bs_ * SB_STRIDE; if (rr_ >= 2048 && rr_ < 2080) rs = rsqrtf(ssqkv[MP + bs_ * TS + rr_ - 2048] * (1.f / 256.f) + EPSN); }
+                float r = rs;
+                if (isk) { float s = (ssq4(acc[ai][0][m][0]) + ssq4(acc[ai][0][m][1])) + (ssq4(acc[ai][1][m][0]) + ssq4(acc[ai][1][m][1])); s = red_fq(s); r = rsqrtf(s * rs * rs * (1.f / 64.f) + EPSN) * rs; }
                 bf16_t* d = (isk ? KN : VB) + (size_t)row * 1024 + head * 64 + 4 * fq;
 #pragma unroll
                 for (int bj = 0; bj < 2; ++bj)
@@ -362,7 +394,8 @@
 template <bool MLA>
 __device__ __forceinline__ void attn_unit(ALAS unsigned char* lds, const AttnUnit u, const bf16_t* __restrict__ Q, const bf16_t* __restrict__ Kn, const bf16_t* __restrict__ Kr,
                                           const bf16_t* __restrict__ V, const bf16_t* __restrict__ Z, bf16_t* __restrict__ U, const float* __restrict__ tbl) {
-    const int tid = threadIdx.x, lane = tid & 63, wid = __builtin_amdgcn_readfirstlane(tid >> 6), l32 = lane & 31, hi = lane >> 5;
+    int tid_ = threadIdx.x; asm volatile("" : "+v"(tid_));
+    const int tid = tid_, lane = tid & 63, wid = __builtin_amdgcn_readfirstlane(tid >> 6), l32 = lane & 31, hi = lane >> 5;
     const int ci = wid >> 1, qh = wid & 1;
     const bool active = ci * 64 + qh * 32 < u.nq;
     const int cq = u.c0 + ci;
@@ -400,9 +433,7 @@
     float mref = 0.f;
     bool first = true;
     f32x16 negm = f32x16{}; asm volatile("" : "+v"(negm));
-    f32x16 o0 = f32x16{}, o1 = f32x16{}, o2 = f32x16{};
-    u32x4 onesw; { const unsigned v1 = (l32 == 0 || l32 == 4) ? 0x3f803f80u : 0u; onesw = (u32x4){v1, v1, v1, v1}; }
-    const bf16x8 onesf = __builtin_bit_cast(bf16x8, onesw);
+    f32x16 o0 = f32x16{}, o1 = f32x16{}; float lrun = 0.f;
     f32x16 p[2];
     const int tgl = (qh * 32 + l32 + 128 - 4 * hi) * 4;
 #define AT_QK(t, sg) do { const int kc_ = u.tf + (t); ALAS unsigned char* sb_ = lds + (sg) * STAGE; ALAS unsigned char* kb_ = sb_ + l32 * KROW + hi * 16; \
@@ -414,13 +445,12 @@
         _Pragma("unroll") for (int d0 = 0; d0 < 4; ++d0) ka_[d0] = *(const ALAS bf16x8*)(kb_ + d0 * 32); \
         _Pragma("unroll") for (int d0 = 0; d0 < 4; ++d0) kb2_[d0] = *(const ALAS bf16x8*)(kb_ + 32 * KROW + d0 * 32); \
         __builtin_amdgcn_sched_barrier(0); \
-        if (near_) p[0] = __builtin_amdgcn_mfma_f32_32x32x16_bf16(ka_[0], qf[0], p[0], 0, 0, 0); else p[0] = __builtin_amdgcn_mfma_f32_32x32x16_bf16(ka_[0], qf[0], negm, 0, 0, 0); \
-        _Pragma("unroll") for (int d0 = 1; d0 < 4; ++d0) p[0] = __builtin_amdgcn_mfma_f32_32x32x16_bf16(ka_[d0], qf[d0], p[0], 0, 0, 0); \
-        if (MLA) { __builtin_amdgcn_sched_barrier(0); ka_[0] = *(const ALAS bf16x8*)(rb_); ka_[1] = *(const ALAS bf16x8*)(rb_ + 32); ka_[2] = *(const ALAS bf16x8*)(rb_ + 32 * RROW); ka_[3] = *(const ALAS bf16x8*)(rb_ + 32 * RROW + 32); __builtin_amdgcn_sched_barrier(0); } \
-        if (near_) p[1] = __builtin_amdgcn_mfma_f32_32x32x16_bf16(kb2_[0], qf[0], p[1], 0, 0, 0); else p[1] = __builtin_amdgcn_mfma_f32_32x32x16_bf16(kb2_[0], qf[0], negm, 0, 0, 0); \
-        _Pragma("unroll") for (int d0 = 1; d0 < 4; ++d0) p[1] = __builtin_amdgcn_mfma_f32_32x32x16_bf16(kb2_[d0], qf[d0], p[1], 0, 0, 0); \
-        if (MLA) { p[0] = __builtin_amdgcn_mfma_f32_32x32x16_bf16(ka_[0], qf[4], p[0], 0, 0, 0); p[1] = __builtin_amdgcn_mfma_f32_32x32x16_bf16(ka_[2], qf[4], p[1], 0, 0, 0); \
-                   p[0] = __builtin_amdgcn_mfma_f32_32x32x16_bf16(ka_[1], qf[ND0 - 1], p[0], 0, 0, 0); p[1] = __builtin_amdgcn_mfma_f32_32x32x16_bf16(ka_[3], qf[ND0 - 1], p[1], 0, 0, 0); } \
+        if (near_) { p[0] = __builtin_amdgcn_mfma_f32_32x32x16_bf16(ka_[0], qf[0], p[0], 0, 0, 0); p[1] = __builtin_amdgcn_mfma_f32_32x32x16_bf16(kb2_[0], qf[0], p[1], 0, 0, 0); } \
+        else       { p[0] = __builtin_amdgcn_mfma_f32_32x32x16_bf16(ka_[0], qf[0], negm, 0, 0, 0); p[1] = __builtin_amdgcn_mfma_f32_32x32x16_bf16(kb2_[0], qf[0], negm, 0, 0, 0); } \
+        _Pragma("unroll") for (int d0 = 1; d0 < 4; ++d0) { p[0] = __builtin_amdgcn_mfma_f32_32x32x16_bf16(ka_[d0], qf[d0], p[0], 0, 0, 0); p[1] = __builtin_amdgcn_mfma_f32_32x32x16_bf16(kb2_[d0], qf[d0], p[1], 0, 0, 0); \
+            if (MLA && d0 == 1) { ka_[0] = *(const ALAS bf16x8*)(rb_); kb2_[0] = *(const ALAS bf16x8*)(rb_ + 32 * RROW); ka_[1] = *(const ALAS bf16x8*)(rb_ + 32); kb2_[1] = *(const ALAS bf16x8*)(rb_ + 32 * RROW + 32); } } \
+        if (MLA) { p[0] = __builtin_amdgcn_mfma_f32_32x32x16_bf16(ka_[0], qf[4], p[0], 0, 0, 0); p[1] = __builtin_amdgcn_mfma_f32_32x32x16_bf16(kb2_[0], qf[4], p[1], 0, 0, 0); \
+                   p[0] = __builtin_amdgcn_mfma_f32_32x32x16_bf16(ka_[1], qf[ND0 - 1], p[0], 0, 0, 0); p[1] = __builtin_amdgcn_mfma_f32_32x32x16_bf16(kb2_[1], qf[ND0 - 1], p[1], 0, 0, 0); } \
         if ((t) == u.nt - 1 && u.lastvalid < 64) { _Pragma("unroll") for (int r = 0; r < 16; ++r) p[1][r] = -__builtin_inff(); } } while (0)
 #define AT_SMPV(t, sg) do { ALAS unsigned char* vb_ = lds + (sg) * STAGE + KBUF + l32 * VROW + hi * 16; \
         bf16x8 vf_[2][4]; \
@@ -435,10 +465,11 @@
             _Pragma("unroll") for (int r = 0; r < 16; ++r) { p[0][r] -= dl; p[1][r] -= dl; } \
             _Pragma("unroll") for (int r = 0; r < 16; ++r) negm[r] = -mref; \
             asm volatile("" : "+v"(negm)); \
-            if (!first) { const float al = __builtin_amdgcn_exp2f(-dl); o2[0] *= al; \
+            if (!first) { const float al = __builtin_amdgcn_exp2f(-dl); lrun *= al; \
                 _Pragma("unroll") for (int r = 0; r < 16; ++r) { o0[r] *= al; o1[r] *= al; } } \
             first = false; } \
         _Pragma("unroll") for (int blk = 0; blk < 2; ++blk) _Pragma("unroll") for (int r = 0; r < 16; ++r) p[blk][r] = __builtin_amdgcn_exp2f(p[blk][r]); \
+        { float ls0 = 0.f, ls1 = 0.f; _Pragma("unroll") for (int r = 0; r < 16; ++r) { ls0 += p[0][r]; ls1 += p[1][r]; } lrun += ls0 + ls1; } \
         bf16x8 pk[4]; \
         _Pragma("unroll") for (int j = 0; j < 4; ++j) { u32x4 w; const int b = j >> 1, r0 = 8 * (j & 1); \
             w.x = pg8::pkbf(p[b][r0 + 0], p[b][r0 + 1]); w.y = pg8::pkbf(p[b][r0 + 2], p[b][r0 + 3]); w.z = pg8::pkbf(p[b][r0 + 4], p[b][r0 + 5]); w.w = pg8::pkbf(p[b][r0 + 6], p[b][r0 + 7]); \
@@ -446,7 +477,7 @@
         _Pragma("unroll") for (int j = 0; j < 4; ++j) { \
             o0 = __builtin_amdgcn_mfma_f32_32x32x16_bf16(vf_[0][j], pk[j], o0, 0, 0, 0); \
             o1 = __builtin_amdgcn_mfma_f32_32x32x16_bf16(vf_[1][j], pk[j], o1, 0, 0, 0); \
-            o2 = __builtin_amdgcn_mfma_f32_32x32x16_bf16(onesf, pk[j], o2, 0, 0, 0); } } while (0)
+            } } while (0)
 #define AT_TAKE(t) (active && (u.tf + (t)) <= cq && (MLA || (u.tf + (t)) >= cq - 8))
     AT_GLOAD(0, 0); AT_SWRITE(0, 0);
     __syncthreads();
@@ -461,7 +492,7 @@
 #undef AT_SMPV
 #undef AT_TAKE
     if (active) {
-        const float inv = 1.f / o2[0];
+        const float inv = 1.f / (lrun + __shfl_xor(lrun, 32));
         const size_t ob = (size_t)qrow * 1024 + u.head * 64 + 4 * hi;
 #pragma unroll
         for (int dblk = 0; dblk < 2; ++dblk)
@@ -495,6 +526,8 @@
 constexpr size_t WS_G1 = 2 * MiB;
 constexpr size_t WS_SW = 2 * MiB + 256 * 1024;
 constexpr size_t WS_SSQ = 3 * MiB;
+constexpr size_t WS_SSQQ = 3 * MiB + 320 * 1024, WS_SSQKV = 3 * MiB + 640 * 1024;
+constexpr size_t WS_RAW2 = 24 * MiB;
 constexpr size_t WS_W_AIN = 4 * MiB, WS_W_AOUT = 12 * MiB, WS_W_BIN = 14 * MiB, WS_W_UQ = 18 * MiB, WS_W_UKV = 20 * MiB, WS_W_BOUT = 22 * MiB;
 constexpr size_t WS_H = 24 * MiB;
 constexpr size_t WS_CKV = 153 * MiB;
@@ -652,7 +685,7 @@
     if (tid < 16) MISC[tid] = 0u;
     __syncthreads();
     XcdBarrier bar; bar.bar = nullptr; bar.x = 0; bar.st = nullptr;
-    if (hi - lo > 1) bar = xcd_barrier_post((unsigned*)(args.ws + WS_BAR), MISC + 8);
+    if (hi - lo > 1) { bar = xcd_barrier_post((unsigned*)(args.ws + WS_BAR), MISC + 8); cg::this_grid().sync(); }
 #ifndef PHMASK
 #define PHMASK 0x7ff
 #endif
@@ -667,7 +700,7 @@
 typedef const __attribute__((address_space(4))) Args* KArgs;
 #define PHASE_ARGS() KArgs A = (KArgs)__builtin_amdgcn_kernarg_segment_ptr(); asm volatile("" : "+s"(A)); unsigned char* ws = A->ws; float* out = A->out; (void)ws; (void)out
 #define WSP(T, off) ((T*)(ws + (off)))
-#define SEAM(k) do { if (IN(k) && IN((k) + 1)) { if ((k) == 0) cg::this_grid().sync(); else xcd_barrier(bar); } } while (0)
+#define SEAM(k) do { if (IN(k) && IN((k) + 1)) { xcd_barrier(bar); } } while (0)
 
     if (IN(0)) REP(0) {
         PHASE_ARGS();
@@ -734,7 +767,7 @@
             if (rr < 2048) cvt8(A->in[5] + ((size_t)bs * 2048 + rr) * 32 + c8 * 8, KR + d);
             else if (rr >= 2080) *(v4u*)(KR + d) = (v4u){0, 0, 0, 0};
         }
-        { float* SSQ = WSP(float, WS_SSQ); for (int i = gt; i < M1; i += NGT) SSQ[i] = 0.f; }
+        { float* SSQ = WSP(float, WS_SSQ); float* SQ2 = WSP(float, WS_SSQQ); float* SQ3 = WSP(float, WS_SSQKV); for (int i = gt; i < M1; i += NGT) { SSQ[i] = 0.f; SQ2[i] = 0.f; SQ3[i] = 0.f; } }
         for (int i = gt; i < 2112 * 16; i += NGT) {
             const int pos = i >> 4, k = i & 15;
             const float inv = exp2f(-(float)k * (13.287712379549449f / 16.f));
@@ -799,50 +832,51 @@
     if (IN(6)) REP(6) {
         PHASE_ARGS();
         int Kop = 1024; asm volatile("" : "+s"(Kop)); pg8::Gemm g{WSP(bf16, WS_YG), WSP(bf16, WS_W_BIN), M1, 1792, Kop}; pg8::StaticOrder S; S.init(M1, 1792, G, bid);
-        pg8::EpiBin E{WSP(bf16, WS_ZB), WSP(float, WS_RAW), WSP(float, WS_SSQ), WSP(float, WS_SW)};
+        pg8::EpiBin E{WSP(bf16, WS_ZB), WSP(bf16, WS_CQ), WSP(bf16, WS_CKV), WSP(float, WS_RAW2), WSP(float, WS_SSQ), WSP(float, WS_SW), A->in[17], A->in[19], WSP(float, WS_SSQQ), WSP(float, WS_SSQKV)};
         pg8::gemm_phase<pg8::EpiBin, pg8::StaticOrder, true, true>(lds, g, S, E);
     }
-    SEAM(6);
-    if (IN(7)) REP(7) {
-        PHASE_ARGS();
-        const float* RAW = WSP(float, WS_RAW); const float* CS = WSP(float, WS_CS); bf16 *CQ = WSP(bf16, WS_CQ), *CKV = WSP(bf16, WS_CKV), *KR = WSP(bf16, WS_KR);
-        const float *gcq = A->in[17], *gckv = A->in[19], *gkr = A->in[24];
-        for (int row = gw; row < M1; row += NGW) {
-            const float* rw = RAW + (size_t)row * 768;
-            int pos; size_t drow, orow;
-            if (row < MP) { pos = row & (SEQ - 1); drow = (size_t)row; orow = (size_t)row; }
-            else { const int rs = row - MP; pos = SEQ + (rs & 31); drow = (size_t)MP + (size_t)(rs >> 5) * SB_STRIDE + 2048 + (rs & 31); orow = (size_t)rs; }
-            float* ockv = (row < MP ? out + O_CKVP : out + O_CKVS) + orow * 256;
-            float* okr = (row < MP ? out + O_KRP : out + O_KRS) + orow * 32;
-            float q[6]; float s = 0.f;
-#pragma unroll
-            for (int j = 0; j < 6; ++j) { q[j] = rw[lane + 64 * j]; s += q[j] * q[j]; }
-            float r = rsqrtf(wave_sum(s) * (1.f / 384.f) + EPSN);
-#pragma unroll
-            for (int j = 0; j < 6; ++j) { const float v = q[j] * r * gcq[lane + 64 * j]; const unsigned b = pk2(v, 0.f); CQ[(size_t)row * 384 + lane + 64 * j] = (bf16)(b & 0xffffu); }
-            const f32x4 kv = *(const f32x4*)(rw + 384 + 4 * lane);
-            r = rsqrtf(wave_sum(pg8::ssq4(kv)) * (1.f / 256.f) + EPSN);
-            const f32x4 kvn = kv * r * *(const f32x4*)(gckv + 4 * lane);
-            *(f32x4*)(ockv + 4 * lane) = kvn;
-            { v2u o; o.x = pk2(kvn[0], kvn[1]); o.y = pk2(kvn[2], kvn[3]); *(v2u*)(CKV + drow * 256 + 4 * lane) = o; }
-            const float kr = lane < 32 ? rw[640 + lane] : 0.f;
-            r = rsqrtf(wave_sum(kr * kr) * (1.f / 32.f) + EPSN);
-            const float kn = kr * r * (lane < 32 ? gkr[lane] : 0.f);
-            const float pr = __shfl_xor(kn, 16);
-            const float cs = CS[pos * 32 + (lane & 15)], sn = CS[pos * 32 + 16 + (lane & 15)];
-            const float ro = (lane & 16) ? (kn * cs + pr * sn) : (kn * cs - pr * sn);
-            if (lane < 32) { okr[lane] = ro; const unsigned b = pk2(ro, 0.f); KR[drow * 32 + lane] = (bf16)(b & 0xffffu); }
-        }
-    }
-    SEAM(7);
+    if (IN(6) && IN(8)) { xcd_barrier(bar); }
     if (IN(8)) REP(8) {
         { PHASE_ARGS(); int Kop = 384; asm volatile("" : "+s"(Kop)); pg8::Gemm g{WSP(bf16, WS_CQ), WSP(bf16, WS_W_UQ), M1, 1536, Kop}; pg8::StaticOrder S; S.init(M1, 1536, G, bid);
-          pg8::EpiUq E{WSP(bf16, WS_QB), A->in[21], A->in[22], WSP(float, WS_CS)};
+          pg8::EpiUq E{WSP(bf16, WS_QB), A->in[21], A->in[22], WSP(float, WS_CS), WSP(float, WS_SSQQ)};
           pg8::gemm_phase<pg8::EpiUq, pg8::StaticOrder, true, true>(lds, g, S, E); }
         __syncthreads();
-        { PHASE_ARGS(); int Kop = 256; asm volatile("" : "+s"(Kop)); pg8::Gemm g{WSP(bf16, WS_CKV), WSP(bf16, WS_W_UKV), R2, 2048, Kop}; pg8::StaticOrder S; S.init(R2, 2048, G, bid);
-          pg8::EpiUkv E{WSP(bf16, WS_KN), WSP(bf16, WS_VB), A->in[23]};
+        { PHASE_ARGS(); int Kop = 256; asm volatile("" : "+s"(Kop)); pg8::Gemm g{WSP(bf16, WS_CKV), WSP(bf16, WS_W_UKV), R2, 2048, Kop}; pg8::StaticOrder S; S.init(R2, 2048, G, G - 1 - bid);
+          pg8::EpiUkv E{WSP(bf16, WS_KN), WSP(bf16, WS_VB), A->in[23], WSP(float, WS_SSQKV)};
           pg8::gemm_phase<pg8::EpiUkv, pg8::StaticOrder, true, true>(lds, g, S, E); }
+        __syncthreads();
+        {
+            PHASE_ARGS();
+            const float* RAW2 = WSP(float, WS_RAW2); const float* CS = WSP(float, WS_CS); const float* SQ3 = WSP(float, WS_SSQKV); bf16* KR = WSP(bf16, WS_KR);
+            const float *gckv = A->in[19], *gkr = A->in[24];
+            unsigned* wq = (unsigned*)(ws + WS_BAR) + 3600;
+            volatile LAS unsigned* slot = (volatile LAS unsigned*)(lds + LDS_MISC + 16);
+            for (;;) {
+                if (tid == 0) slot[0] = atomicAdd(wq, 1u);
+                __syncthreads();
+                const unsigned ch = slot[0];
+                __syncthreads();
+                if (ch >= (unsigned)(M1 / 128)) break;
+              for (int rix = 0; rix < 16; ++rix) { const int row = (int)ch * 128 + rix * 8 + wave;
+                const float* rw = RAW2 + (size_t)row * 288;
+                int pos; size_t drow, orow;
+                if (row < MP) { pos = row & (SEQ - 1); drow = (size_t)row; orow = (size_t)row; }
+                else { const int rs = row - MP; pos = SEQ + (rs & 31); drow = (size_t)MP + (size_t)(rs >> 5) * SB_STRIDE + 2048 + (rs & 31); orow = (size_t)rs; }
+                float* ockv = (row < MP ? out + O_CKVP : out + O_CKVS) + orow * 256;
+                float* okr = (row < MP ? out + O_KRP : out + O_KRS) + orow * 32;
+                const f32x4 kv = *(const f32x4*)(rw + 4 * lane);
+                const float kr = lane < 32 ? rw[256 + lane] : 0.f;
+                float r = rsqrtf(SQ3[row] * (1.f / 256.f) + EPSN);
+                *(f32x4*)(ockv + 4 * lane) = kv * r * *(const f32x4*)(gckv + 4 * lane);
+                r = rsqrtf(wave_sum(kr * kr) * (1.f / 32.f) + EPSN);
+                const float kn = kr * r * (lane < 32 ? gkr[lane] : 0.f);
+                const float pr = __shfl_xor(kn, 16);
+                const float cs = CS[pos * 32 + (lane & 15)], sn = CS[pos * 32 + 16 + (lane & 15)];
+                const float ro = (lane & 16) ? (kn * cs + pr * sn) : (kn * cs - pr * sn);
+                if (lane < 32) { okr[lane] = ro; const unsigned b = pk2(ro, 0.f); KR[drow * 32 + lane] = (bf16)(b & 0xffffu); }
+              }
+            }
+        }
     }
     SEAM(8);
     if (IN(9)) REP(9) {
```

After: 3.154 ms. No clear change (-0.3%).
